# Kernel optimization log

Hardware: AMD Instinct MI355X
Metric: run time of the kernel (lower is better)

## Reference

```python
"""Hybrid bidirectional encoder trunk: 4 interleaved layers (Fourier mixer, windowed GQA with sinks, differential attention, Fourier mixer), each followed by a conv-gated MLP, every sub-layer adaLN-modulated by a per-sequence conditioning vector.

Inputs:
  x_prompt (BATCH, SEQ, D_MODEL), x_sample (DEC_BATCH, DEC_SEQ, D_MODEL)
  c_prompt (BATCH, D_MODEL), c_sample (DEC_BATCH, D_MODEL)
  weights stacked over layers (adaLN, norms, channel mixer) or over the layers of each mixer type.
Outputs: (y_prompt (BATCH, SEQ, D_MODEL), y_sample (DEC_BATCH, DEC_SEQ, D_MODEL)).
"""
import math
import jax, jax.numpy as jnp
from jax import lax

D_MODEL = 1024
BATCH = 2
SEQ = 16384
DEPTH = 4
DEC_BATCH = 32
DEC_SEQ = 2048

N_MIXERS = 3
N_A = (DEPTH + 2) // 3
N_B = (DEPTH + 1) // 3
N_C = DEPTH // 3
FNET_GROUPS = 4
FNET_GROUP_DIM = D_MODEL // FNET_GROUPS
HEAD_DIM = 64
SWA_Q_HEADS = D_MODEL // HEAD_DIM
SWA_KV_HEADS = 4
SWA_GROUP = SWA_Q_HEADS // SWA_KV_HEADS
WINDOW = 128
BLOCK = 128
DIFF_HEADS = D_MODEL // (2 * HEAD_DIM)
D_DIFF = DIFF_HEADS * 2 * HEAD_DIM
D_FF = 2816
CONV_WIDTH = 3
ROPE_THETA = 10000.0
EPS = 1e-6
NEG = -1e30


def rms_norm(x, g):
    xf = x.astype(jnp.float32)
    y = xf * lax.rsqrt(jnp.mean(xf * xf, axis=-1, keepdims=True) + EPS)
    return (y * g.astype(jnp.float32)).astype(x.dtype)


def rope_tables(seq):
    inv = 1.0 / (ROPE_THETA ** (jnp.arange(0, HEAD_DIM, 2, dtype=jnp.float32) / HEAD_DIM))
    ang = jnp.arange(seq, dtype=jnp.float32)[:, None] * inv[None, :]
    return jnp.cos(ang), jnp.sin(ang)


def apply_rope(x, cos, sin):
    half = HEAD_DIM // 2
    shp = (1, cos.shape[0]) + (1,) * (x.ndim - 3) + (half,)
    c = cos.reshape(shp)
    s = sin.reshape(shp)
    xf = x.astype(jnp.float32)
    x1, x2 = xf[..., :half], xf[..., half:]
    return jnp.concatenate([x1 * c - x2 * s, x2 * c + x1 * s], axis=-1).astype(x.dtype)


def fourier_mixer(h, w_o, b_o):
    B, S, D = h.shape
    hg = h.astype(jnp.float32).reshape(B, S, FNET_GROUPS, FNET_GROUP_DIM)
    f = jnp.fft.fftn(hg, axes=(1, 3), norm="ortho").real
    return f.reshape(B, S, D).astype(h.dtype) @ w_o + b_o


def windowed_gqa(h, w_qkv, q_g, k_g, sink, w_o, cos, sin):
    B, S, _ = h.shape
    nq = SWA_Q_HEADS * HEAD_DIM
    nkv = SWA_KV_HEADS * HEAD_DIM
    qkv = h @ w_qkv
    q = qkv[..., :nq].reshape(B, S, SWA_KV_HEADS, SWA_GROUP, HEAD_DIM)
    k = qkv[..., nq:nq + nkv].reshape(B, S, SWA_KV_HEADS, HEAD_DIM)
    v = qkv[..., nq + nkv:].reshape(B, S, SWA_KV_HEADS, HEAD_DIM)
    q = apply_rope(rms_norm(q, q_g), cos, sin)
    k = apply_rope(rms_norm(k, k_g), cos, sin)
    pad = ((0, 0), (BLOCK, BLOCK), (0, 0), (0, 0))
    kp = jnp.pad(k, pad)
    vp = jnp.pad(v, pad)
    nb = S // BLOCK
    qb = jnp.moveaxis(q.reshape(B, nb, BLOCK, SWA_KV_HEADS, SWA_GROUP, HEAD_DIM), 1, 0)
    sink_f = sink.astype(jnp.float32).reshape(SWA_KV_HEADS, SWA_GROUP)[None, :, :, None, None]
    scale = HEAD_DIM ** -0.5

    def block(args):
        n, q_blk = args
        start = n * BLOCK
        k_blk = lax.dynamic_slice_in_dim(kp, start, 3 * BLOCK, axis=1)
        v_blk = lax.dynamic_slice_in_dim(vp, start, 3 * BLOCK, axis=1)
        s = jnp.einsum('bqhgd,bkhd->bhgqk', q_blk, k_blk).astype(jnp.float32) * scale
        qi = start + jnp.arange(BLOCK)
        kj = start - BLOCK + jnp.arange(3 * BLOCK)
        valid = (jnp.abs(qi[:, None] - kj[None, :]) <= WINDOW) & (kj >= 0)[None, :] & (kj < S)[None, :]
        s = jnp.where(valid, s, NEG)
        m = jnp.maximum(jnp.max(s, axis=-1, keepdims=True), sink_f)
        e = jnp.exp(s - m)
        denom = jnp.sum(e, axis=-1, keepdims=True) + jnp.exp(sink_f - m)
        p = (e / denom).astype(v_blk.dtype)
        return jnp.einsum('bhgqk,bkhd->bqhgd', p, v_blk)

    o = lax.map(block, (jnp.arange(nb), qb))
    o = jnp.moveaxis(o, 0, 1).reshape(B, S, nq)
    return o @ w_o


def diff_attention(h, w_qkv, q_g, k_g, lq1, lk1, lq2, lk2, subln_g, w_o, cos, sin, lambda_init):
    B, S, _ = h.shape
    nqk = DIFF_HEADS * 2 * HEAD_DIM
    qkv = h @ w_qkv
    q = qkv[..., :nqk].reshape(B, S, DIFF_HEADS, 2, HEAD_DIM)
    k = qkv[..., nqk:2 * nqk].reshape(B, S, DIFF_HEADS, 2, HEAD_DIM)
    v = qkv[..., 2 * nqk:].reshape(B, S, DIFF_HEADS, 2 * HEAD_DIM)
    q = apply_rope(rms_norm(q, q_g), cos, sin)
    k = apply_rope(rms_norm(k, k_g), cos, sin)
    f32 = jnp.float32
    lam = (jnp.exp(jnp.sum(lq1.astype(f32) * lk1.astype(f32)))
           - jnp.exp(jnp.sum(lq2.astype(f32) * lk2.astype(f32))) + lambda_init)
    nb = S // BLOCK
    qb = jnp.moveaxis(q.reshape(B, nb, BLOCK, DIFF_HEADS, 2, HEAD_DIM), 1, 0)
    scale = HEAD_DIM ** -0.5

    def block(q_blk):
        s = jnp.einsum('bqhcd,bkhcd->bhcqk', q_blk, k).astype(f32) * scale
        p = jax.nn.softmax(s, axis=-1)
        a = (p[:, :, 0] - lam * p[:, :, 1]).astype(v.dtype)
        return jnp.einsum('bhqk,bkhe->bqhe', a, v)

    o = lax.map(block, qb)
    o = jnp.moveaxis(o, 0, 1).reshape(B, S, DIFF_HEADS, 2 * HEAD_DIM)
    o = rms_norm(o, subln_g) * (1.0 - lambda_init)
    return o.reshape(B, S, D_DIFF) @ w_o


def conv_glu_ffn(h, w_gate, w_up, conv_w, conv_b, w_down):
    g = h @ w_gate
    u = h @ w_up
    gp = jnp.pad(g, ((0, 0), (1, 1), (0, 0)))
    g = gp[:, :-2] * conv_w[0] + gp[:, 1:-1] * conv_w[1] + gp[:, 2:] * conv_w[2] + conv_b
    return (jax.nn.silu(g) * u) @ w_down


def _trunk(x, c, p):
    S = x.shape[1]
    cos, sin = rope_tables(S)
    c_act = jax.nn.silu(c)
    for i in range(DEPTH):
        mod = c_act @ p["ada_w"][i] + p["ada_b"][i]
        sh1, sc1, g1, sh2, sc2, g2 = jnp.split(mod[:, None, :], 6, axis=-1)
        h = rms_norm(x, p["norm1_g"][i]) * (1 + sc1) + sh1
        kind, j = i % N_MIXERS, i // N_MIXERS
        if kind == 0:
            y = fourier_mixer(h, p["fnet_w"][j], p["fnet_b"][j])
        elif kind == 1:
            y = windowed_gqa(h, p["swa_w_qkv"][j], p["swa_q_g"][j], p["swa_k_g"][j],
                             p["swa_sink"][j], p["swa_w_o"][j], cos, sin)
        else:
            lambda_init = 0.8 - 0.6 * math.exp(-0.3 * i)
            y = diff_attention(h, p["diff_w_qkv"][j], p["diff_q_g"][j], p["diff_k_g"][j],
                               p["diff_lq1"][j], p["diff_lk1"][j], p["diff_lq2"][j], p["diff_lk2"][j],
                               p["diff_subln_g"][j], p["diff_w_o"][j], cos, sin, lambda_init)
        x = x + g1 * y
        h = rms_norm(x, p["norm2_g"][i]) * (1 + sc2) + sh2
        x = x + g2 * conv_glu_ffn(h, p["ffn_w_gate"][i], p["ffn_w_up"][i], p["ffn_conv_w"][i],
                                  p["ffn_conv_b"][i], p["ffn_w_down"][i])
    return x


def setup_inputs(seed: int = 0) -> dict:
    key = jax.random.key(seed)
    ks = jax.random.split(key, 40)
    cnt = [0]

    def nrm(shape, scale):
        k = ks[cnt[0]]
        cnt[0] += 1
        return jax.random.normal(k, shape, jnp.float32) * scale

    D = D_MODEL
    qkv_swa = (SWA_Q_HEADS + 2 * SWA_KV_HEADS) * HEAD_DIM
    qkv_diff = 3 * D_DIFF
    nq = SWA_Q_HEADS * HEAD_DIM
    return {
        "x_prompt": nrm((BATCH, SEQ, D), 1.0),
        "x_sample": nrm((DEC_BATCH, DEC_SEQ, D), 1.0),
        "c_prompt": nrm((BATCH, D), 1.0),
        "c_sample": nrm((DEC_BATCH, D), 1.0),
        "ada_w": nrm((DEPTH, D, 6 * D), 0.5 * D ** -0.5),
        "ada_b": nrm((DEPTH, 6 * D), 0.02),
        "norm1_g": 1.0 + nrm((DEPTH, D), 0.02),
        "norm2_g": 1.0 + nrm((DEPTH, D), 0.02),
        "fnet_w": nrm((N_A, D, D), D ** -0.5),
        "fnet_b": nrm((N_A, D), 0.02),
        "swa_w_qkv": nrm((N_B, D, qkv_swa), D ** -0.5),
        "swa_q_g": 1.0 + nrm((N_B, HEAD_DIM), 0.02),
        "swa_k_g": 1.0 + nrm((N_B, HEAD_DIM), 0.02),
        "swa_sink": nrm((N_B, SWA_Q_HEADS), 0.5),
        "swa_w_o": nrm((N_B, nq, D), nq ** -0.5),
        "diff_w_qkv": nrm((N_C, D, qkv_diff), D ** -0.5),
        "diff_q_g": 1.0 + nrm((N_C, HEAD_DIM), 0.02),
        "diff_k_g": 1.0 + nrm((N_C, HEAD_DIM), 0.02),
        "diff_lq1": nrm((N_C, HEAD_DIM), 0.1),
        "diff_lk1": nrm((N_C, HEAD_DIM), 0.1),
        "diff_lq2": nrm((N_C, HEAD_DIM), 0.1),
        "diff_lk2": nrm((N_C, HEAD_DIM), 0.1),
        "diff_subln_g": 1.0 + nrm((N_C, 2 * HEAD_DIM), 0.02),
        "diff_w_o": nrm((N_C, D_DIFF, D), D_DIFF ** -0.5),
        "ffn_w_gate": nrm((DEPTH, D, D_FF), D ** -0.5),
        "ffn_w_up": nrm((DEPTH, D, D_FF), D ** -0.5),
        "ffn_conv_w": nrm((DEPTH, CONV_WIDTH, D_FF), CONV_WIDTH ** -0.5),
        "ffn_conv_b": nrm((DEPTH, D_FF), 0.02),
        "ffn_w_down": nrm((DEPTH, D_FF, D), D_FF ** -0.5),
    }


def reference(x_prompt, x_sample, c_prompt, c_sample, ada_w, ada_b, norm1_g, norm2_g,
              fnet_w, fnet_b, swa_w_qkv, swa_q_g, swa_k_g, swa_sink, swa_w_o,
              diff_w_qkv, diff_q_g, diff_k_g, diff_lq1, diff_lk1, diff_lq2, diff_lk2,
              diff_subln_g, diff_w_o, ffn_w_gate, ffn_w_up, ffn_conv_w, ffn_conv_b, ffn_w_down):
    p = {
        "ada_w": ada_w, "ada_b": ada_b, "norm1_g": norm1_g, "norm2_g": norm2_g,
        "fnet_w": fnet_w, "fnet_b": fnet_b,
        "swa_w_qkv": swa_w_qkv, "swa_q_g": swa_q_g, "swa_k_g": swa_k_g,
        "swa_sink": swa_sink, "swa_w_o": swa_w_o,
        "diff_w_qkv": diff_w_qkv, "diff_q_g": diff_q_g, "diff_k_g": diff_k_g,
        "diff_lq1": diff_lq1, "diff_lk1": diff_lk1, "diff_lq2": diff_lq2, "diff_lk2": diff_lk2,
        "diff_subln_g": diff_subln_g, "diff_w_o": diff_w_o,
        "ffn_w_gate": ffn_w_gate, "ffn_w_up": ffn_w_up, "ffn_conv_w": ffn_conv_w,
        "ffn_conv_b": ffn_conv_b, "ffn_w_down": ffn_w_down,
    }
    y_prompt = _trunk(x_prompt, c_prompt, p)
    y_sample = _trunk(x_sample, c_sample, p)
    return (y_prompt, y_sample)
```

## Files before the change

### kernel.hip

```cpp
#include <hip/hip_runtime.h>
#include <hip/hip_cooperative_groups.h>
#include <cstdio>
#include <cstdint>
#include <cmath>
namespace cg = cooperative_groups;

#define LAS __attribute__((address_space(3)))
typedef unsigned short bf16_t;
typedef short bf16x8 __attribute__((ext_vector_type(8)));
typedef short s16x4 __attribute__((ext_vector_type(4)));
typedef float f32x4 __attribute__((ext_vector_type(4)));
typedef float f32x2 __attribute__((ext_vector_type(2)));
typedef float f32x16 __attribute__((ext_vector_type(16)));
typedef unsigned u32x4 __attribute__((ext_vector_type(4)));
typedef unsigned u32x2 __attribute__((ext_vector_type(2)));

constexpr int T = 98304, TP = 32768, SP = 16384, SS = 2048, DM = 1024, FF = 2816, NSEQ = 34;
constexpr float EPS = 1e-6f;
constexpr float LOG2E = 1.4426950408889634f;
constexpr size_t MiB = 1u << 20;
constexpr size_t WS_DC = 1 * MiB, WS_D1 = WS_DC + 262144, WS_D2 = WS_D1 + 131072, WS_TWP = WS_D2 + 131072, WS_TWS = WS_TWP + 131072;
constexpr size_t WS_ROPE = 2 * MiB, WS_MOD = 6 * MiB;
constexpr size_t WS_FNET = 10 * MiB, WS_SWAQKV = 14 * MiB, WS_SWAWO = 17 * MiB, WS_DIFFQKV = 19 * MiB, WS_DIFFWO = 25 * MiB;
constexpr size_t WS_GU = 27 * MiB, GU_STRIDE = (size_t)5632 * 1024 * 2, WS_DOWN = 71 * MiB, DOWN_STRIDE = (size_t)1024 * 2816 * 2;
constexpr size_t WS_HALO = 96 * MiB, WS_H = 130 * MiB, WS_BIG = 322 * MiB, WS_VT = 706 * MiB, WS_END = 898 * MiB;
static_assert(WS_GU + 4 * GU_STRIDE <= WS_DOWN && WS_DOWN + 4 * DOWN_STRIDE <= WS_HALO, "ws map");
static_assert(WS_HALO + (size_t)3072 * 2816 * 4 <= WS_H && WS_H + (size_t)T * 1024 * 2 <= WS_BIG && WS_BIG + (size_t)T * 2048 * 2 <= WS_VT, "ws map");
static_assert(WS_BIG + (size_t)T * FF * 2 <= WS_END && WS_VT + (size_t)T * 1024 * 2 <= WS_END, "ws map");
constexpr int LDS_BYTES = 147456;

__device__ __forceinline__ unsigned cvt_pk_bf16(float lo, float hi) { unsigned r; asm volatile("v_cvt_pk_bf16_f32 %0, %1, %2" : "=v"(r) : "v"(lo), "v"(hi)); return r; }
__device__ __forceinline__ float bf2f(unsigned short b) { return __uint_as_float(((unsigned)b) << 16); }
__device__ __forceinline__ unsigned short f2bf(float f) { return (unsigned short)(cvt_pk_bf16(f, 0.f) & 0xffffu); }
__device__ __forceinline__ int seq_of(int row) { return row < TP ? (row >> 14) : 2 + ((row - TP) >> 11); }
__device__ __forceinline__ int pos_of(int row) { return row < TP ? (row & (SP - 1)) : ((row - TP) & (SS - 1)); }
__device__ __forceinline__ float wave_sum(float v) {
#pragma unroll
    for (int o = 1; o < 64; o <<= 1) v += __shfl_xor(v, o);
    return v;
}

namespace pg8 {
constexpr int BM = 256, BK = 64, HALF = 128, HTB = HALF * BK * 2, STAGE_BYTES = 8 * HTB;
__host__ __device__ __forceinline__ int lds_byte(int r, int c) { const int st = (r >> 4) * 2 + (c >> 5), rr = r & 15, cc = c & 31, ob = rr * 64 + cc * 2; return st * 1024 + (ob ^ (((ob >> 9) & 1) << 5)); }
__host__ __device__ __forceinline__ void stage_rc(int b, int& R, int& C) { const int st = b / 1024, sb = b % 1024, swz = sb ^ (((sb >> 9) & 1) << 5); R = (st >> 1) * 16 + swz / 64; C = (st & 1) * 32 + (swz % 64) / 2; }
__host__ __device__ __forceinline__ int perm32(int rho) { const int n = rho >> 4, i = rho & 15; return 8 * (i >> 2) + 4 * n + (i & 3); }
struct Unit { int pm, pn, z; };
__device__ __forceinline__ void tile_of(int L, int nM, int nN, int& pm, int& pn) {
    const int nwg = nM * nN; int wgid = L;
    { const int q = nwg / 8, r = nwg % 8, xcd = wgid % 8, off = wgid / 8; wgid = (xcd < r ? xcd * (q + 1) : r * (q + 1) + (xcd - r) * q) + off; }
    const int nig = 8 * nN, gid = wgid / nig, fm = gid * 8, gsz = (nM - fm) < 8 ? (nM - fm) : 8;
    pm = fm + ((wgid % nig) % gsz); pn = (wgid % nig) / gsz;
}
template <class P>
__device__ __forceinline__ void gemm_phase(LAS unsigned char* lds, const P& p) {
    int tid = threadIdx.x; asm volatile("" : "+v"(tid));
    const int wid = __builtin_amdgcn_readfirstlane(tid >> 6), lane = tid & 63, wr = wid >> 2, wc = wid & 3, fr = lane & 15, fq = lane >> 4;
    const int K = p.K, nt = K / BK;
    unsigned voffA[2], voffB[2];
#pragma unroll
    for (int i = 0; i < 2; ++i) { int R, C; stage_rc(tid * 16 + i * 8192, R, C); const int Rb = (R & ~31) + perm32(R & 31);
        voffA[i] = p.a_rowoff(R) + (unsigned)C * 2u; voffB[i] = p.b_rowoff(Rb) + (unsigned)C * 2u; }
    const size_t kstep = (size_t)(BK * 2);
    const size_t hstepA = p.a_hstep(), hstepB = p.b_hstep();
    const unsigned ldsw = (unsigned)wid * 1024u;
    const int aoff = lds_byte(wr * 64 + fr, fq * 8), boff = lds_byte(wc * 32 + fr, fq * 8);
#define PG8_SA(b, h) (((b) * 2 + (h)) * HTB)
#define PG8_SB(b, h) ((4 + (b) * 2 + (h)) * HTB)
#define PG8_STAGE(bufoff, gbase, voff) do { _Pragma("unroll") for (int _i = 0; _i < 2; ++_i) \
        __builtin_amdgcn_global_load_lds((const unsigned*)((const char*)(gbase) + (voff)[_i]), (LAS unsigned*)(lds + (bufoff) + ldsw + _i * 8192), 16, 0, 0); } while (0)
#define PG8_LDA(dst, b, h) do { _Pragma("unroll") for (int m = 0; m < 4; ++m) _Pragma("unroll") for (int k = 0; k < 2; ++k) dst[m][k] = *(const LAS bf16x8*)(lds + PG8_SA(b, h) + aoff + m * 2048 + k * 1024); } while (0)
#define PG8_LDB(dst, b, h) do { _Pragma("unroll") for (int n = 0; n < 2; ++n) _Pragma("unroll") for (int k = 0; k < 2; ++k) dst[n][k] = *(const LAS bf16x8*)(lds + PG8_SB(b, h) + boff + n * 2048 + k * 1024); } while (0)
#define PG8_MMA(ai, bj, At, Bt) do { __builtin_amdgcn_s_setprio(1); _Pragma("unroll") for (int m = 0; m < 4; ++m) _Pragma("unroll") for (int n = 0; n < 2; ++n) _Pragma("unroll") for (int k = 0; k < 2; ++k) \
        acc[ai][bj][m][n] = __builtin_amdgcn_mfma_f32_16x16x32_bf16(Bt[n][k], At[m][k], acc[ai][bj][m][n], 0, 0, 0); __builtin_amdgcn_s_setprio(0); } while (0)
#define PG8_WAIT_V(n) asm volatile("s_waitcnt vmcnt(" #n ")" ::: "memory")
#define PG8_WAIT_L(n) asm volatile("s_waitcnt lgkmcnt(" #n ")" ::: "memory")
#define PG8_BAR __builtin_amdgcn_s_barrier()
#define PG8_SCHED __builtin_amdgcn_sched_barrier(0)
    Unit cur, nxt; int ui = 0;
    if (!p.next(0, cur)) return;
    f32x4 acc[2][2][4][2];
#pragma unroll
    for (int a = 0; a < 2; ++a)
#pragma unroll
        for (int b = 0; b < 2; ++b)
#pragma unroll
            for (int m = 0; m < 4; ++m)
#pragma unroll
                for (int n = 0; n < 2; ++n) acc[a][b][m][n] = (f32x4){0.f, 0.f, 0.f, 0.f};
    bf16x8 At[4][2], B0[2][2], B1[2][2];
    const char* cA = p.a_base(cur); const char* cB = p.b_base(cur);
    PG8_STAGE(PG8_SB(0, 0), cB, voffB); PG8_STAGE(PG8_SB(0, 1), cB + hstepB, voffB); PG8_STAGE(PG8_SA(0, 0), cA, voffA); PG8_STAGE(PG8_SA(0, 1), cA + hstepA, voffA);
    if (wr == 1) PG8_BAR;
    PG8_WAIT_V(2); PG8_BAR;
    PG8_STAGE(PG8_SB(1, 0), cB + kstep, voffB); PG8_STAGE(PG8_SA(1, 0), cA + kstep, voffA); PG8_STAGE(PG8_SB(1, 1), cB + hstepB + kstep, voffB);
    PG8_WAIT_V(6); PG8_BAR;
    for (;;) {
        const bool has_next = p.next(ui + 1, nxt);
        const char* nA = has_next ? p.a_base(nxt) : cA; const char* nB = has_next ? p.b_base(nxt) : cB;
        for (int t = 0; t < nt; t += 2) {
            const bool last = (t == nt - 2);
            const char* a1 = cA + (size_t)(t + 1) * kstep;
            const char* a2 = last ? nA : cA + (size_t)(t + 2) * kstep; const char* b2 = last ? nB : cB + (size_t)(t + 2) * kstep;
            const char* a3 = a2 + kstep; const char* b3 = b2 + kstep;
            PG8_LDB(B0, 0, 0); PG8_LDB(B1, 0, 1); PG8_SCHED; PG8_LDA(At, 0, 0); PG8_STAGE(PG8_SA(1, 1), a1 + hstepA, voffA);
            PG8_WAIT_V(8); PG8_WAIT_L(0); PG8_BAR; PG8_MMA(0, 0, At, B0); PG8_MMA(0, 1, At, B1); PG8_BAR; PG8_SCHED;
            PG8_LDA(At, 0, 1); PG8_STAGE(PG8_SB(0, 0), b2, voffB); PG8_STAGE(PG8_SB(0, 1), b2 + hstepB, voffB); PG8_STAGE(PG8_SA(0, 0), a2, voffA);
            PG8_WAIT_V(8); PG8_WAIT_L(0); PG8_BAR; PG8_MMA(1, 0, At, B0); PG8_MMA(1, 1, At, B1); PG8_BAR; PG8_SCHED;
            PG8_LDB(B0, 1, 0); PG8_LDB(B1, 1, 1); PG8_SCHED; PG8_LDA(At, 1, 0); PG8_STAGE(PG8_SA(0, 1), a2 + hstepA, voffA);
            PG8_WAIT_V(8); PG8_WAIT_L(0); PG8_BAR; PG8_MMA(0, 0, At, B0); PG8_MMA(0, 1, At, B1); PG8_BAR; PG8_SCHED;
            PG8_LDA(At, 1, 1); PG8_STAGE(PG8_SB(1, 0), b3, voffB); PG8_STAGE(PG8_SB(1, 1), b3 + hstepB, voffB); PG8_STAGE(PG8_SA(1, 0), a3, voffA);
            PG8_WAIT_V(8); PG8_WAIT_L(0); PG8_BAR; PG8_MMA(1, 0, At, B0); PG8_MMA(1, 1, At, B1); PG8_BAR; PG8_SCHED;
        }
        if (wr == 0) PG8_BAR;
        { int fr_ = fr, fq_ = fq; asm volatile("" : "+v"(fr_), "+v"(fq_)); p.epi(acc, cur, wr, wc, fr_, fq_); }
        if (!has_next) break;
#pragma unroll
        for (int a = 0; a < 2; ++a)
#pragma unroll
            for (int b = 0; b < 2; ++b)
#pragma unroll
                for (int m = 0; m < 4; ++m)
#pragma unroll
                    for (int n = 0; n < 2; ++n) acc[a][b][m][n] = (f32x4){0.f, 0.f, 0.f, 0.f};
        cur = nxt; cA = nA; cB = nB; ++ui;
        if (wr == 1) PG8_BAR;
    }
    PG8_WAIT_V(0);
    PG8_BAR;
#undef PG8_SA
#undef PG8_SB
#undef PG8_STAGE
#undef PG8_LDA
#undef PG8_LDB
#undef PG8_MMA
#undef PG8_WAIT_V
#undef PG8_WAIT_L
#undef PG8_BAR
#undef PG8_SCHED
}
typedef f32x4 Acc[2][2][4][2];
__device__ __forceinline__ void store_tile_bf16(Acc& acc, bf16_t* base, size_t ldc, int wr, int wc, int fr, int fq) {
#pragma unroll
    for (int ai = 0; ai < 2; ++ai)
#pragma unroll
        for (int m = 0; m < 4; ++m) { bf16_t* rowp = base + (size_t)(ai * HALF + wr * 64 + m * 16 + fr) * ldc + wc * 32 + 8 * fq;
#pragma unroll
            for (int bj = 0; bj < 2; ++bj) { const f32x4 v0 = acc[ai][bj][m][0], v1 = acc[ai][bj][m][1]; u32x4 w;
                w.x = cvt_pk_bf16(v0[0], v0[1]); w.y = cvt_pk_bf16(v0[2], v0[3]); w.z = cvt_pk_bf16(v1[0], v1[1]); w.w = cvt_pk_bf16(v1[2], v1[3]);
                *(u32x4*)(rowp + bj * HALF) = w; } }
}
}
using pg8::Unit; using pg8::Acc; using pg8::tile_of;

struct ProbQKV {
    int K; const char* H; const char* W; int nqk, nv; bf16_t* QKout; int ldq; bf16_t* VTout; int G, c;
    __device__ __forceinline__ unsigned a_rowoff(int R) const { return (unsigned)R * 2048u; }
    __device__ __forceinline__ unsigned b_rowoff(int R) const { return (unsigned)R * 2048u; }
    __device__ __forceinline__ size_t a_hstep() const { return (size_t)128 * 2048; }
    __device__ __forceinline__ size_t b_hstep() const { return (size_t)128 * 2048; }
    __device__ __forceinline__ bool next(int i, Unit& u) const { long L = (long)i * G + c; const int n0 = 384 * nqk, n1 = 384 * nv;
        if (L < n0) { u.z = 0; tile_of((int)L, 384, nqk, u.pm, u.pn); return true; } L -= n0;
        if (L < n1) { u.z = 1; tile_of((int)L, nv, 384, u.pm, u.pn); return true; } return false; }
    __device__ __forceinline__ const char* a_base(const Unit& u) const { return u.z == 0 ? H + (size_t)u.pm * 256 * 2048 : W + (size_t)(nqk * 256 + u.pm * 256) * 2048; }
    __device__ __forceinline__ const char* b_base(const Unit& u) const { return u.z == 0 ? W + (size_t)u.pn * 256 * 2048 : H + (size_t)u.pn * 256 * 2048; }
    __device__ __forceinline__ void epi(Acc& acc, const Unit& u, int wr, int wc, int fr, int fq) const {
        bf16_t* base; size_t ldc;
        if (u.z == 0) { ldc = (size_t)ldq; base = QKout + (size_t)u.pm * 256 * ldc + u.pn * 256; } else { ldc = (size_t)T; base = VTout + (size_t)u.pm * 256 * ldc + u.pn * 256; }
        pg8::store_tile_bf16(acc, base, ldc, wr, wc, fr, fq);
    }
};
struct ProbResid {
    int K; const char* A; unsigned a_pitch; const char* W; const float* xin0; const float* xin1; float* out; const float* gate; const float* bias; int G, c;
    __device__ __forceinline__ unsigned a_rowoff(int R) const { return (unsigned)R * a_pitch; }
    __device__ __forceinline__ unsigned b_rowoff(int R) const { return (unsigned)R * (unsigned)(K * 2); }
    __device__ __forceinline__ size_t a_hstep() const { return (size_t)128 * a_pitch; }
    __device__ __forceinline__ size_t b_hstep() const { return (size_t)128 * K * 2; }
    __device__ __forceinline__ bool next(int i, Unit& u) const { const long L = (long)i * G + c; if (L >= 1536) return false; u.z = 0; tile_of((int)L, 384, 4, u.pm, u.pn); return true; }
    __device__ __forceinline__ const char* a_base(const Unit& u) const { return A + (size_t)u.pm * 256 * a_pitch; }
    __device__ __forceinline__ const char* b_base(const Unit& u) const { return W + (size_t)u.pn * 256 * K * 2; }
    __device__ __forceinline__ void epi(Acc& acc, const Unit& u, int wr, int wc, int fr, int fq) const {
        const int row0 = u.pm * 256; const float* gp = gate + (size_t)seq_of(row0) * 6144;
#pragma unroll
        for (int bj = 0; bj < 2; ++bj) { const int col = u.pn * 256 + bj * 128 + wc * 32 + 8 * fq;
            const f32x4 g0 = *(const f32x4*)(gp + col), g1 = *(const f32x4*)(gp + col + 4);
            f32x4 b0 = (f32x4){0.f, 0.f, 0.f, 0.f}, b1 = b0; if (bias) { b0 = *(const f32x4*)(bias + col); b1 = *(const f32x4*)(bias + col + 4); }
#pragma unroll
            for (int ai = 0; ai < 2; ++ai)
#pragma unroll
                for (int m = 0; m < 4; ++m) { const int row = row0 + ai * 128 + wr * 64 + m * 16 + fr;
                    const float* xs = (row < TP ? xin0 + (size_t)row * 1024 : xin1 + (size_t)(row - TP) * 1024) + col;
                    const f32x4 x0 = *(const f32x4*)xs, x1 = *(const f32x4*)(xs + 4);
                    float* op = out + (size_t)row * 1024 + col;
                    *(f32x4*)op = x0 + g0 * (acc[ai][bj][m][0] + b0); *(f32x4*)(op + 4) = x1 + g1 * (acc[ai][bj][m][1] + b1); } }
    }
};
struct ProbHalo {
    int K; const char* H; const char* W; float* Gh; int G, c;
    __device__ __forceinline__ unsigned a_rowoff(int R) const { return (unsigned)(64 * (R >> 1) + 63 * (R & 1)) * 2048u; }
    __device__ __forceinline__ unsigned b_rowoff(int R) const { return (unsigned)R * 2048u; }
    __device__ __forceinline__ size_t a_hstep() const { return (size_t)4096 * 2048; }
    __device__ __forceinline__ size_t b_hstep() const { return (size_t)256 * 2048; }
    __device__ __forceinline__ bool next(int i, Unit& u) const { const long L = (long)i * G + c; if (L >= 132) return false; u.z = 0; u.pm = (int)(L % 12); u.pn = (int)(L / 12); return true; }
    __device__ __forceinline__ const char* a_base(const Unit& u) const { return H + (size_t)u.pm * 8192 * 2048; }
    __device__ __forceinline__ const char* b_base(const Unit& u) const { return W + (size_t)u.pn * 512 * 2048; }
    __device__ __forceinline__ void epi(Acc& acc, const Unit& u, int wr, int wc, int fr, int fq) const {
#pragma unroll
        for (int ai = 0; ai < 2; ++ai)
#pragma unroll
            for (int m = 0; m < 4; ++m) { float* rp = Gh + (size_t)(u.pm * 256 + ai * 128 + wr * 64 + m * 16 + fr) * FF + u.pn * 256 + wc * 32 + 8 * fq;
#pragma unroll
                for (int bj = 0; bj < 2; ++bj) { *(f32x4*)(rp + bj * 128) = acc[ai][bj][m][0]; *(f32x4*)(rp + bj * 128 + 4) = acc[ai][bj][m][1]; } }
    }
};
struct ProbGateUp {
    int K; const char* H; const char* W; const float* Gh; const float* cw; const float* cb; bf16_t* act; int G, c;
    __device__ __forceinline__ unsigned a_rowoff(int R) const { return (unsigned)R * 2048u; }
    __device__ __forceinline__ unsigned b_rowoff(int R) const { return (unsigned)R * 2048u; }
    __device__ __forceinline__ size_t a_hstep() const { return (size_t)128 * 2048; }
    __device__ __forceinline__ size_t b_hstep() const { return (size_t)128 * 2048; }
    __device__ __forceinline__ bool next(int i, Unit& u) const { const long L = (long)i * G + c; if (L >= 384 * 22) return false; u.z = 0; tile_of((int)L, 384, 22, u.pm, u.pn); return true; }
    __device__ __forceinline__ const char* a_base(const Unit& u) const { return H + (size_t)u.pm * 256 * 2048; }
    __device__ __forceinline__ const char* b_base(const Unit& u) const { return W + (size_t)u.pn * 256 * 2048; }
    __device__ __forceinline__ void epi(Acc& acc, const Unit& u, int wr, int wc, int fr, int fq) const {
        const int lane = threadIdx.x & 63;
        const int colb = u.pn * 128 + wc * 32 + 8 * fq;
        float w0[8], w1[8], w2[8], bb[8];
#pragma unroll
        for (int q = 0; q < 2; ++q) { const f32x4 a = *(const f32x4*)(cw + colb + 4 * q), b = *(const f32x4*)(cw + FF + colb + 4 * q), cc = *(const f32x4*)(cw + 2 * FF + colb + 4 * q), d = *(const f32x4*)(cb + colb + 4 * q);
#pragma unroll
            for (int j = 0; j < 4; ++j) { w0[4 * q + j] = a[j]; w1[4 * q + j] = b[j]; w2[4 * q + j] = cc[j]; bb[4 * q + j] = d[j]; } }
        const int src_up = (fr == 0) ? lane + 15 : lane - 1, src_dn = (fr == 15) ? lane - 15 : lane + 1;
#pragma unroll
        for (int ai = 0; ai < 2; ++ai) {
            const int blk = u.pm * 4 + ai * 2 + wr;
            const bool first = blk < 512 ? ((blk & 255) == 0) : (((blk - 512) & 31) == 0);
            const bool lastb = blk < 512 ? ((blk & 255) == 255) : (((blk - 512) & 31) == 31);
            float hp[8], hn[8];
#pragma unroll
            for (int q = 0; q < 2; ++q) { f32x4 a = (f32x4){0.f, 0.f, 0.f, 0.f}, b = a;
                if (!first) a = *(const f32x4*)(Gh + (size_t)(2 * (blk - 1) + 1) * FF + colb + 4 * q);
                if (!lastb) b = *(const f32x4*)(Gh + (size_t)(2 * (blk + 1)) * FF + colb + 4 * q);
#pragma unroll
                for (int j = 0; j < 4; ++j) { hp[4 * q + j] = a[j]; hn[4 * q + j] = b[j]; } }
#pragma unroll
            for (int n = 0; n < 2; ++n)
#pragma unroll
                for (int j = 0; j < 4; ++j) { const int cidx = 4 * n + j; float rup[4], rdn[4];
#pragma unroll
                    for (int m = 0; m < 4; ++m) { const float gv = acc[ai][0][m][n][j]; rup[m] = __shfl(gv, src_up); rdn[m] = __shfl(gv, src_dn); }
#pragma unroll
                    for (int m = 0; m < 4; ++m) {
                        const float prev = (fr == 0) ? (m == 0 ? hp[cidx] : rup[m == 0 ? 0 : m - 1]) : rup[m];
                        const float nextv = (fr == 15) ? (m == 3 ? hn[cidx] : rdn[m == 3 ? 3 : m + 1]) : rdn[m];
                        const float cv = w0[cidx] * prev + w1[cidx] * acc[ai][0][m][n][j] + w2[cidx] * nextv + bb[cidx];
                        const float sg = __builtin_amdgcn_rcpf(1.0f + __expf(-cv));
                        acc[ai][0][m][n][j] = cv * sg * acc[ai][1][m][n][j]; } }
#pragma unroll
            for (int m = 0; m < 4; ++m) { const int row = u.pm * 256 + ai * 128 + wr * 64 + m * 16 + fr; const f32x4 v0 = acc[ai][0][m][0], v1 = acc[ai][0][m][1]; u32x4 w;
                w.x = cvt_pk_bf16(v0[0], v0[1]); w.y = cvt_pk_bf16(v0[2], v0[3]); w.z = cvt_pk_bf16(v1[0], v1[1]); w.w = cvt_pk_bf16(v1[2], v1[3]);
                *(u32x4*)(act + (size_t)row * FF + colb) = w; }
        }
    }
};
struct ProbF0 {
    int K; const char* Dc; const char* H; bf16_t* ZT; int part; int G, c;
    __device__ __forceinline__ unsigned a_rowoff(int R) const { return (unsigned)R * 512u; }
    __device__ __forceinline__ unsigned b_rowoff(int R) const { return (unsigned)R * (part == 0 ? 128u * 2048u : 16u * 2048u); }
    __device__ __forceinline__ size_t a_hstep() const { return (size_t)128 * 512; }
    __device__ __forceinline__ size_t b_hstep() const { return (size_t)2048; }
    __device__ __forceinline__ bool next(int i, Unit& u) const { const long L = (long)i * G + c; const int nct = part == 0 ? 128 : 256; if (L >= 8 * nct) return false;
        u.pn = (int)(L / 8); u.pm = (int)(L & 1); u.z = (int)((L >> 1) & 3); return true; }
    __device__ __forceinline__ const char* a_base(const Unit& u) const { return Dc + (size_t)u.pm * 256 * 512; }
    __device__ __forceinline__ const char* b_base(const Unit& u) const {
        const int ct = u.pn; const int tok = part == 0 ? (ct >> 6) * SP + 2 * (ct & 63) : TP + (ct >> 3) * SS + 2 * (ct & 7);
        return H + (size_t)tok * 2048 + u.z * 512; }
    __device__ __forceinline__ void epi(Acc& acc, const Unit& u, int wr, int wc, int fr, int fq) const {
        const int jb0 = (part == 0 ? 0 : 256) + 2 * u.pn;
#pragma unroll
        for (int ai = 0; ai < 2; ++ai)
#pragma unroll
            for (int m = 0; m < 4; ++m) { const int kc = ai * 128 + wr * 64 + m * 16 + fr; bf16_t* rp = ZT + (size_t)(u.z * 256 + kc) * (2 * T) + u.pm * 128 + wc * 32 + 8 * fq;
#pragma unroll
                for (int bj = 0; bj < 2; ++bj) { const f32x4 v0 = acc[ai][bj][m][0], v1 = acc[ai][bj][m][1]; u32x4 w;
                    w.x = cvt_pk_bf16(v0[0], v0[1]); w.y = cvt_pk_bf16(v0[2], v0[3]); w.z = cvt_pk_bf16(v1[0], v1[1]); w.w = cvt_pk_bf16(v1[2], v1[3]);
                    *(u32x4*)(rp + (size_t)(jb0 + bj) * 256) = w; } }
    }
};
struct ProbF1 {
    int K; const char* D1; bf16_t* ZT; const f32x2* TWp; const f32x2* TWs; int G, c;
    __device__ __forceinline__ unsigned a_rowoff(int R) const { return (unsigned)R * 512u; }
    __device__ __forceinline__ unsigned b_rowoff(int R) const { return (unsigned)R * 512u; }
    __device__ __forceinline__ size_t a_hstep() const { return (size_t)128 * 512; }
    __device__ __forceinline__ size_t b_hstep() const { return (size_t)128 * 512; }
    __device__ __forceinline__ bool next(int i, Unit& u) const { const long L = (long)i * G + c; if (L >= 3072) return false; u.pm = 0; u.pn = (int)(L / 3); u.z = (int)(L % 3); return true; }
    __device__ __forceinline__ const char* a_base(const Unit&) const { return D1; }
    __device__ __forceinline__ const char* b_base(const Unit& u) const { return (const char*)ZT + ((size_t)u.pn * (2 * T) + (size_t)u.z * 65536) * 2; }
    __device__ __forceinline__ void epi(Acc& acc, const Unit& u, int wr, int wc, int fr, int fq) const {
        bf16_t* reg = ZT + (size_t)u.pn * (2 * T) + (size_t)u.z * 65536;
#pragma unroll
        for (int m = 0; m < 4; ++m) { const int k1 = wr * 64 + m * 16 + fr;
#pragma unroll
            for (int bj = 0; bj < 2; ++bj) {
                int n2b; size_t off; const f32x2* tw;
                if (u.z == 0) { n2b = wc * 32 + 8 * fq; tw = TWp + k1 * 128 + n2b; off = (size_t)((k1 * 2 + bj) * 2) * 128 + n2b; }
                else { n2b = 8 * (fq & 1); const int blo = 8 * bj + 2 * wc + (fq >> 1); tw = TWs + k1 * 16 + n2b; off = (size_t)((k1 * 16 + blo) * 2) * 16 + n2b; }
                const int ro_stride = (u.z == 0) ? 128 : 16;
                float re[8], im[8];
#pragma unroll
                for (int n = 0; n < 2; ++n)
#pragma unroll
                    for (int j = 0; j < 4; ++j) { const f32x2 t = tw[4 * n + j]; const float a = acc[0][bj][m][n][j], b = acc[1][bj][m][n][j];
                        re[4 * n + j] = a * t.x + b * t.y; im[4 * n + j] = b * t.x - a * t.y; }
                u32x4 wre, wim;
                wre.x = cvt_pk_bf16(re[0], re[1]); wre.y = cvt_pk_bf16(re[2], re[3]); wre.z = cvt_pk_bf16(re[4], re[5]); wre.w = cvt_pk_bf16(re[6], re[7]);
                wim.x = cvt_pk_bf16(im[0], im[1]); wim.y = cvt_pk_bf16(im[2], im[3]); wim.z = cvt_pk_bf16(im[4], im[5]); wim.w = cvt_pk_bf16(im[6], im[7]);
                *(u32x4*)(reg + off) = wre; *(u32x4*)(reg + off + ro_stride) = wim; asm volatile("" ::: "memory"); } }
    }
};
struct ProbF2p {
    int K; const char* D2; const char* ZT; bf16_t* F; int G, c;
    __device__ __forceinline__ unsigned a_rowoff(int R) const { return (unsigned)R * 512u; }
    __device__ __forceinline__ unsigned b_rowoff(int R) const { return (unsigned)R * (unsigned)(2 * T * 2); }
    __device__ __forceinline__ size_t a_hstep() const { return (size_t)128 * 512; }
    __device__ __forceinline__ size_t b_hstep() const { return (size_t)128 * (2 * T * 2); }
    __device__ __forceinline__ bool next(int i, Unit& u) const { const long L = (long)i * G + c; if (L >= 1024) return false; u.pm = 0; u.pn = (int)(L >> 2); u.z = (int)(L & 3); return true; }
    __device__ __forceinline__ const char* a_base(const Unit&) const { return D2; }
    __device__ __forceinline__ const char* b_base(const Unit& u) const { return ZT + (size_t)u.z * 256 * (2 * T * 2) + (size_t)u.pn * 512; }
    __device__ __forceinline__ void epi(Acc& acc, const Unit& u, int wr, int wc, int fr, int fq) const {
        const int k1 = u.pn >> 1, b = u.pn & 1;
#pragma unroll
        for (int m = 0; m < 4; ++m) { const int k2 = wr * 64 + m * 16 + fr; bf16_t* rp = F + (size_t)(b * SP + k1 + 128 * k2) * 1024 + u.z * 256 + wc * 32 + 8 * fq;
#pragma unroll
            for (int bj = 0; bj < 2; ++bj) { const f32x4 v0 = acc[0][bj][m][0], v1 = acc[0][bj][m][1]; u32x4 w;
                w.x = cvt_pk_bf16(v0[0], v0[1]); w.y = cvt_pk_bf16(v0[2], v0[3]); w.z = cvt_pk_bf16(v1[0], v1[1]); w.w = cvt_pk_bf16(v1[2], v1[3]);
                *(u32x4*)(rp + bj * 128) = w; } }
    }
};

__device__ __forceinline__ int crow(int r, int hi) { return (r & 3) + 8 * (r >> 2) + 4 * hi; }
struct AttnArgs {
    const bf16_t* QK; int ldq;
    const bf16_t* VT;
    bf16_t* O;
    int seq0, S, qpos0;
    int qcol0, kcol, vrow0, ocol0;
    int kt_lo, kt_hi;
    float sink2a, sink2b;
    float lam, post;
    const float* subg;
};
template <int MODE>
__device__ __forceinline__ void attn_unit(unsigned char* lds, const AttnArgs& a) {
    constexpr int KW = MODE == 0 ? 64 : 128, DV = MODE == 0 ? 64 : 128, NDB = DV / 32, KPB = (KW + 8) * 2, VPB = 144, NLD = MODE == 0 ? 1 : 2;
    int tid = threadIdx.x; asm volatile("" : "+v"(tid));
    const int lane = tid & 63, r32 = lane & 31, hi = lane >> 5; const int wid = __builtin_amdgcn_readfirstlane(tid >> 6), wg = wid >> 2, wq = wid & 3;
    unsigned char* Ks = lds; unsigned char* Vs = lds + 64 * KPB;
    const int qrow = a.seq0 + a.qpos0 + wq * 32 + r32;
    bf16x8 qr[4];
    { const bf16_t* qp = a.QK + (size_t)qrow * a.ldq + a.qcol0 + wg * 64 + hi * 8;
#pragma unroll
      for (int d0 = 0; d0 < 4; ++d0) qr[d0] = *(const bf16x8*)(qp + d0 * 16); }
    const int coff = MODE == 0 ? 0 : wg * 64;
    f32x16 o[NDB];
#pragma unroll
    for (int i = 0; i < NDB; ++i)
#pragma unroll
        for (int r = 0; r < 16; ++r) o[i][r] = 0.f;
    float mrun = -1e30f, lrun = 0.f;
    u32x4 kreg[NLD], vreg[NLD];
    const int NT = a.kt_hi - a.kt_lo;
    auto prefetch = [&](int kt) {
        const int kp0 = kt * 64;
#pragma unroll
        for (int i = 0; i < NLD; ++i) { const int idx = tid + 512 * i;
            if (MODE == 0) { const int key = idx >> 3, ch = idx & 7; kreg[i] = *(const u32x4*)(a.QK + (size_t)(a.seq0 + kp0 + key) * a.ldq + a.kcol + ch * 8); }
            else { const int key = idx >> 4, ch = idx & 15; kreg[i] = *(const u32x4*)(a.QK + (size_t)(a.seq0 + kp0 + key) * a.ldq + a.kcol + ch * 8); }
            const int d = idx >> 3, ch = idx & 7; vreg[i] = *(const u32x4*)(a.VT + (size_t)(a.vrow0 + d) * T + a.seq0 + kp0 + ch * 8); }
    };
    prefetch(a.kt_lo);
    for (int t = 0; t < NT; ++t) {
        __syncthreads();
#pragma unroll
        for (int i = 0; i < NLD; ++i) { const int idx = tid + 512 * i;
            if (MODE == 0) { const int key = idx >> 3, ch = idx & 7; *(u32x4*)(Ks + key * KPB + ch * 16) = kreg[i]; }
            else { const int key = idx >> 4, ch = idx & 15; *(u32x4*)(Ks + key * KPB + ch * 16) = kreg[i]; }
            const int d = idx >> 3, ch = idx & 7; *(u32x4*)(Vs + d * VPB + ch * 16) = vreg[i]; }
        __syncthreads();
        if (t + 1 < NT) prefetch(a.kt_lo + t + 1);
        const int kp0 = (a.kt_lo + t) * 64;
        f32x16 s[2];
#pragma unroll
        for (int kb = 0; kb < 2; ++kb) {
#pragma unroll
            for (int r = 0; r < 16; ++r) s[kb][r] = 0.f;
#pragma unroll
            for (int d0 = 0; d0 < 4; ++d0) { const bf16x8 kf = *(const bf16x8*)(Ks + (32 * kb + r32) * KPB + (coff + 16 * d0 + 8 * hi) * 2);
                s[kb] = __builtin_amdgcn_mfma_f32_32x32x16_bf16(kf, qr[d0], s[kb], 0, 0, 0); }
        }
        if (MODE == 0) { const int qi = a.qpos0 + wq * 32 + r32;
#pragma unroll
            for (int kb = 0; kb < 2; ++kb)
#pragma unroll
                for (int r = 0; r < 16; ++r) { const int dlt = qi - (kp0 + 32 * kb + crow(r, hi)); if (dlt > 128 || dlt < -128) s[kb][r] = -INFINITY; } }
        float mx = s[0][0];
#pragma unroll
        for (int r = 1; r < 16; ++r) mx = fmaxf(mx, s[0][r]);
#pragma unroll
        for (int r = 0; r < 16; ++r) mx = fmaxf(mx, s[1][r]);
        mx = fmaxf(mx, __shfl_xor(mx, 32));
        const float mnew = fmaxf(mrun, mx), alpha = __builtin_amdgcn_exp2f(mrun - mnew); mrun = mnew;
        float ps = 0.f;
#pragma unroll
        for (int kb = 0; kb < 2; ++kb)
#pragma unroll
            for (int r = 0; r < 16; ++r) { const float pv = __builtin_amdgcn_exp2f(s[kb][r] - mnew); s[kb][r] = pv; ps += pv; }
        lrun = lrun * alpha + ps;
#pragma unroll
        for (int i = 0; i < NDB; ++i)
#pragma unroll
            for (int r = 0; r < 16; ++r) o[i][r] *= alpha;
        bf16x8 pk[2][2];
#pragma unroll
        for (int kb = 0; kb < 2; ++kb)
#pragma unroll
            for (int kg = 0; kg < 2; ++kg) { u32x4 w; w.x = cvt_pk_bf16(s[kb][8 * kg + 0], s[kb][8 * kg + 1]); w.y = cvt_pk_bf16(s[kb][8 * kg + 2], s[kb][8 * kg + 3]);
                w.z = cvt_pk_bf16(s[kb][8 * kg + 4], s[kb][8 * kg + 5]); w.w = cvt_pk_bf16(s[kb][8 * kg + 6], s[kb][8 * kg + 7]); pk[kb][kg] = __builtin_bit_cast(bf16x8, w); }
#pragma unroll
        for (int i = 0; i < NDB; ++i)
#pragma unroll
            for (int kb = 0; kb < 2; ++kb)
#pragma unroll
                for (int kg = 0; kg < 2; ++kg) { const unsigned char* vp = Vs + (32 * i + r32) * VPB + (32 * kb + 16 * kg + 4 * hi) * 2;
                    const s16x4 lo = *(const s16x4*)vp, h4 = *(const s16x4*)(vp + 16);
                    const bf16x8 vf = (bf16x8){lo[0], lo[1], lo[2], lo[3], h4[0], h4[1], h4[2], h4[3]};
                    o[i] = __builtin_amdgcn_mfma_f32_32x32x16_bf16(vf, pk[kb][kg], o[i], 0, 0, 0); }
    }
    const float ltot = lrun + __shfl_xor(lrun, 32);
    if (MODE == 0) {
        const float sk = wg == 0 ? a.sink2a : a.sink2b; const float mf = fmaxf(mrun, sk), al = __builtin_amdgcn_exp2f(mrun - mf);
        const float inv = al / (ltot * al + __builtin_amdgcn_exp2f(sk - mf));
        bf16_t* op = a.O + (size_t)qrow * 1024 + a.ocol0 + wg * 64 + 4 * hi;
#pragma unroll
        for (int i = 0; i < NDB; ++i)
#pragma unroll
            for (int rq = 0; rq < 4; ++rq) { u32x2 w; w.x = cvt_pk_bf16(o[i][4 * rq] * inv, o[i][4 * rq + 1] * inv); w.y = cvt_pk_bf16(o[i][4 * rq + 2] * inv, o[i][4 * rq + 3] * inv);
                *(u32x2*)(op + 32 * i + 8 * rq) = w; }
    } else {
        const float inv = 1.0f / ltot;
        float* X = (float*)lds;
        __syncthreads();
        if (wg == 1) {
#pragma unroll
            for (int i = 0; i < NDB; ++i)
#pragma unroll
                for (int rq = 0; rq < 4; ++rq) *(f32x4*)(X + (wq * 32 + r32) * 132 + 32 * i + 8 * rq + 4 * hi) = (f32x4){o[i][4 * rq] * inv, o[i][4 * rq + 1] * inv, o[i][4 * rq + 2] * inv, o[i][4 * rq + 3] * inv};
        }
        __syncthreads();
        if (wg == 0) {
            float ss = 0.f;
#pragma unroll
            for (int i = 0; i < NDB; ++i)
#pragma unroll
                for (int rq = 0; rq < 4; ++rq) { const f32x4 x1 = *(const f32x4*)(X + (wq * 32 + r32) * 132 + 32 * i + 8 * rq + 4 * hi);
#pragma unroll
                    for (int j = 0; j < 4; ++j) { const float v = o[i][4 * rq + j] * inv - a.lam * x1[j]; o[i][4 * rq + j] = v; ss += v * v; } }
            ss += __shfl_xor(ss, 32);
            const float rs = rsqrtf(ss * (1.0f / 128.0f) + EPS) * a.post;
            bf16_t* op = a.O + (size_t)qrow * 1024 + a.ocol0 + 4 * hi;
#pragma unroll
            for (int i = 0; i < NDB; ++i)
#pragma unroll
                for (int rq = 0; rq < 4; ++rq) { const f32x4 g = *(const f32x4*)(a.subg + 32 * i + 8 * rq + 4 * hi); u32x2 w;
                    w.x = cvt_pk_bf16(o[i][4 * rq] * rs * g[0], o[i][4 * rq + 1] * rs * g[1]); w.y = cvt_pk_bf16(o[i][4 * rq + 2] * rs * g[2], o[i][4 * rq + 3] * rs * g[3]);
                    *(u32x2*)(op + 32 * i + 8 * rq) = w; }
        }
    }
}

__device__ __forceinline__ void transpose_item(const float* W, int K, int N, bf16_t* WT, int mode, float* scr, int item, int lane) {
    const int nblk = N / 32, kb = item / nblk, nb = item % nblk, k0 = 64 * kb, n0 = 32 * nb;
    const int drow = mode == 0 ? n0 : ((n0 >> 7) * 256 + (n0 & 127) + (mode == 2 ? 128 : 0));
#pragma unroll 8
    for (int i = 0; i < 32; ++i) { const int kk = 2 * i + (lane >> 5); scr[kk * 33 + (lane & 31)] = W[(size_t)(k0 + kk) * N + n0 + (lane & 31)]; }
    __builtin_amdgcn_fence(__ATOMIC_ACQ_REL, "wavefront"); asm volatile("s_waitcnt lgkmcnt(0)" ::: "memory");
    const int cc = lane & 7;
#pragma unroll
    for (int j = 0; j < 4; ++j) { const int n = (lane >> 3) + 8 * j; const float* s = scr + (8 * cc) * 33 + n;
        u32x4 o; o.x = cvt_pk_bf16(s[0 * 33], s[1 * 33]); o.y = cvt_pk_bf16(s[2 * 33], s[3 * 33]); o.z = cvt_pk_bf16(s[4 * 33], s[5 * 33]); o.w = cvt_pk_bf16(s[6 * 33], s[7 * 33]);
        *(u32x4*)(WT + (size_t)(drow + n) * K + k0 + 8 * cc) = o; }
    asm volatile("s_waitcnt lgkmcnt(0)" ::: "memory"); __builtin_amdgcn_fence(__ATOMIC_ACQ_REL, "wavefront");
}
__device__ __forceinline__ void prep_phase(const float* x0, const float* x1, const float* g, const float* modl, int shc, int scc, bf16_t* Hh, int gw, int ngw, int lane) {
    asm volatile("" : "+v"(lane));
    for (int row = gw; row < T; row += ngw) {
        const float* xr = (row < TP ? x0 + (size_t)row * 1024 : x1 + (size_t)(row - TP) * 1024);
        const float* mp = modl + (size_t)seq_of(row) * 6144;
        f32x4 v[4]; float s = 0.f;
#pragma unroll
        for (int j = 0; j < 4; ++j) { v[j] = *(const f32x4*)(xr + 4 * lane + 256 * j); s += (v[j][0] * v[j][0] + v[j][1] * v[j][1]) + (v[j][2] * v[j][2] + v[j][3] * v[j][3]); }
        const float rs = rsqrtf(wave_sum(s) * (1.0f / 1024.0f) + EPS);
#pragma unroll
        for (int j = 0; j < 4; ++j) { const int cidx = 4 * lane + 256 * j; const f32x4 gg = *(const f32x4*)(g + cidx), sc = *(const f32x4*)(mp + scc * 1024 + cidx), sh = *(const f32x4*)(mp + shc * 1024 + cidx);
            const f32x4 y = v[j] * rs * gg * (sc + 1.0f) + sh; u32x2 w; w.x = cvt_pk_bf16(y[0], y[1]); w.y = cvt_pk_bf16(y[2], y[3]);
            *(u32x2*)(Hh + (size_t)row * 1024 + cidx) = w; }
    }
}
__device__ __forceinline__ void qkpost_phase(bf16_t* QK, int ldq, int nq_heads, int nk_heads, const float* qg, const float* kg, const f32x2* RT, int gw, int ngw, int lane) {
    asm volatile("" : "+v"(lane));
    const float gq = qg[lane] * (0.125f * LOG2E), gk = kg[lane];
    for (int row = gw; row < T; row += ngw) {
        const f32x2 cs = RT[(size_t)pos_of(row) * 32 + (lane & 31)];
        bf16_t* rp = QK + (size_t)row * ldq + lane;
        for (int h = 0; h < nq_heads + nk_heads; ++h) {
            const float x = bf2f(rp[h * 64]);
            const float ss = wave_sum(x * x);
            const float y = x * rsqrtf(ss * (1.0f / 64.0f) + EPS) * (h < nq_heads ? gq : gk);
            const float pr = __shfl_xor(y, 32);
            const float ov = lane < 32 ? (y * cs.x - pr * cs.y) : (y * cs.x + pr * cs.y);
            rp[h * 64] = f2bf(ov);
        }
    }
}

#ifndef PHASES
#define PHASES 0xFFFFFF
#endif
#define EN(b) ((PHASES >> (b)) & 1)
struct Args { const float* in[29]; float* out; unsigned char* ws; };

__global__ void __launch_bounds__(512, 2) fwd_kernel(Args args) {
    extern __shared__ __attribute__((aligned(16))) unsigned char lds[];
    cg::grid_group grid = cg::this_grid();
    const int tid = threadIdx.x, lane = tid & 63, wave = __builtin_amdgcn_readfirstlane(tid >> 6);
    const int G = gridDim.x, bx = blockIdx.x;
    const int vcu = (G % 8 == 0) ? (bx % 8) * (G / 8) + bx / 8 : bx;
    const int gw = vcu * 8 + wave, ngw = G * 8;
    const __attribute__((address_space(4))) Args* ap = (const __attribute__((address_space(4))) Args*)__builtin_amdgcn_kernarg_segment_ptr();
    asm volatile("" : "+s"(ap));
    unsigned char* ws = ap->ws;
    LAS unsigned char* lds3 = (LAS unsigned char*)lds;
#define mod ((float*)(ws + WS_MOD))
#define Hh ((bf16_t*)(ws + WS_H))
#define BIG ((bf16_t*)(ws + WS_BIG))
#define VTB ((bf16_t*)(ws + WS_VT))
#define Gh ((float*)(ws + WS_HALO))
#define RT ((const f32x2*)(ws + WS_ROPE))
#define OPQ() asm volatile("" : "+s"(ws), "+s"(out), "+s"(ap))
    float* out = ap->out;

    if (EN(0)) {
        float* cact = (float*)lds;
        for (int idx = tid; idx < NSEQ * 1024; idx += 512) { const int b = idx >> 10, k = idx & 1023; const float cv = b < 2 ? ap->in[2][b * 1024 + k] : ap->in[3][(b - 2) * 1024 + k];
            cact[idx] = cv * __builtin_amdgcn_rcpf(1.0f + __expf(-cv)); }
        __syncthreads();
        for (int item = bx + G * wave; item < 384; item += G * 8) {
            const int li = item / 96, n = (item % 96) * 64 + lane;
            const float* wp = ap->in[4] + (size_t)li * 1024 * 6144 + n;
            float acc[NSEQ];
#pragma unroll
            for (int b = 0; b < NSEQ; ++b) acc[b] = 0.f;
            for (int k4 = 0; k4 < 256; ++k4) {
                const float w0 = wp[(size_t)(4 * k4) * 6144], w1 = wp[(size_t)(4 * k4 + 1) * 6144], w2 = wp[(size_t)(4 * k4 + 2) * 6144], w3 = wp[(size_t)(4 * k4 + 3) * 6144];
#pragma unroll
                for (int b = 0; b < NSEQ; ++b) { const f32x4 cv = *(const f32x4*)(cact + b * 1024 + 4 * k4); acc[b] += (cv[0] * w0 + cv[1] * w1) + (cv[2] * w2 + cv[3] * w3); }
            }
            const float bias = ap->in[5][li * 6144 + n];
#pragma unroll
            for (int b = 0; b < NSEQ; ++b) mod[(size_t)(li * NSEQ + b) * 6144 + n] = acc[b] + bias;
        }
        __syncthreads();
        float* scr = (float*)(lds + wave * 16384);
        for (int mi = 0; mi < 18; ++mi) {
            const float* W; int K, N, mode = 0; bf16_t* WT;
            if (mi < 2) { W = ap->in[8] + (size_t)mi * 1024 * 1024; K = 1024; N = 1024; WT = (bf16_t*)(ws + WS_FNET) + (size_t)mi * 1024 * 1024; }
            else if (mi == 2) { W = ap->in[10]; K = 1024; N = 1536; WT = (bf16_t*)(ws + WS_SWAQKV); }
            else if (mi == 3) { W = ap->in[14]; K = 1024; N = 1024; WT = (bf16_t*)(ws + WS_SWAWO); }
            else if (mi == 4) { W = ap->in[15]; K = 1024; N = 3072; WT = (bf16_t*)(ws + WS_DIFFQKV); }
            else if (mi == 5) { W = ap->in[23]; K = 1024; N = 1024; WT = (bf16_t*)(ws + WS_DIFFWO); }
            else if (mi < 10) { const int l = mi - 6; W = ap->in[24] + (size_t)l * 1024 * FF; K = 1024; N = FF; WT = (bf16_t*)(ws + WS_GU + l * GU_STRIDE); mode = 1; }
            else if (mi < 14) { const int l = mi - 10; W = ap->in[25] + (size_t)l * 1024 * FF; K = 1024; N = FF; WT = (bf16_t*)(ws + WS_GU + l * GU_STRIDE); mode = 2; }
            else { const int l = mi - 14; W = ap->in[28] + (size_t)l * FF * 1024; K = FF; N = 1024; WT = (bf16_t*)(ws + WS_DOWN + l * DOWN_STRIDE); }
            const int nitems = (K / 64) * (N / 32);
            for (int it = gw; it < nitems; it += ngw) transpose_item(W, K, N, WT, mode, scr, it, lane);
        }
        const int gt = vcu * 512 + tid, ngt = G * 512;
        bf16_t* Dc = (bf16_t*)(ws + WS_DC); bf16_t* D1 = (bf16_t*)(ws + WS_D1); bf16_t* D2 = (bf16_t*)(ws + WS_D2);
        f32x2* TWp = (f32x2*)(ws + WS_TWP); f32x2* TWs = (f32x2*)(ws + WS_TWS); f32x2* RTw = (f32x2*)(ws + WS_ROPE);
        for (int e = gt; e < 512 * 256; e += ngt) { const int r = e >> 8, cc = e & 255, ri = r >> 8, kc = r & 255; const float rev = (float)((cc * kc) & 255) * (1.0f / 256.0f);
            const float v = ri == 0 ? __builtin_amdgcn_cosf(rev) : -__builtin_amdgcn_sinf(rev); Dc[e] = f2bf(v * 0.0625f); }
        const float r128 = 0.08838834764831845f;
        for (int e = gt; e < 256 * 256; e += ngt) { const int r = e >> 8, cc = e & 255, ro = r >> 7, k1 = r & 127, ri = cc >> 7, n1 = cc & 127; const float rev = (float)((n1 * k1) & 127) * (1.0f / 128.0f);
            const float cs = __builtin_amdgcn_cosf(rev), sn = __builtin_amdgcn_sinf(rev);
            const float v = ro == 0 ? (ri == 0 ? cs : sn) : (ri == 0 ? -sn : cs); D1[e] = f2bf(v * r128);
            const float v2 = ro == 0 ? (ri == 0 ? cs : sn) : 0.f; D2[e] = f2bf(v2 * r128); }
        for (int e = gt; e < 128 * 128; e += ngt) { const int k1 = e >> 7, n2 = e & 127; const float rev = (float)(n2 * k1) * (1.0f / 16384.0f); TWp[e] = (f32x2){__builtin_amdgcn_cosf(rev), __builtin_amdgcn_sinf(rev)}; }
        for (int e = gt; e < 128 * 16; e += ngt) { const int k1 = e >> 4, n2 = e & 15; const float rev = (float)(n2 * k1) * (1.0f / 2048.0f); TWs[e] = (f32x2){__builtin_amdgcn_cosf(rev), __builtin_amdgcn_sinf(rev)}; }
        for (int e = gt; e < SP * 32; e += ngt) { const int pos = e >> 5, i = e & 31; double iv = 1.0; if (i & 1) iv *= 0.7498942093324559; if (i & 2) iv *= 0.5623413251903491; if (i & 4) iv *= 0.31622776601683794; if (i & 8) iv *= 0.1; if (i & 16) iv *= 0.01;
            double rv = (double)pos * iv * 0.15915494309189535; rv -= floor(rv); const float rev = (float)rv;
            RTw[e] = (f32x2){__builtin_amdgcn_cosf(rev), __builtin_amdgcn_sinf(rev)}; }
    }
    grid.sync(); OPQ();

    for (int layer = 0; layer < 4; ++layer) {
        const int kind = layer % 3, jm = layer / 3;
        const float* modl = mod + (size_t)layer * NSEQ * 6144;
        const float* xs0 = layer == 0 ? ap->in[0] : out; const float* xs1 = layer == 0 ? ap->in[1] : out + (size_t)TP * 1024;
        if (EN(1)) prep_phase(xs0, xs1, ap->in[6] + layer * 1024, modl, 0, 1, Hh, gw, ngw, lane);
        grid.sync(); OPQ();
        const char* wo_w; const float* wo_b = nullptr;
        if (kind == 0) {
            for (int part = 0; part < 2; ++part) { ProbF0 p{256, (const char*)(ws + WS_DC), (const char*)Hh, BIG, part, G, bx}; if (EN(2)) pg8::gemm_phase(lds3, p); }
            grid.sync(); OPQ();
            { ProbF1 p{256, (const char*)(ws + WS_D1), BIG, (const f32x2*)(ws + WS_TWP), (const f32x2*)(ws + WS_TWS), G, bx}; if (EN(3)) pg8::gemm_phase(lds3, p); }
            grid.sync(); OPQ();
            { ProbF2p p{256, (const char*)(ws + WS_D2), (const char*)BIG, Hh, G, bx}; if (EN(4)) pg8::gemm_phase(lds3, p); }
            if (EN(5)) {
                constexpr float C16[16] = {1.f, 0.9238795325112867f, 0.7071067811865476f, 0.3826834323650898f, 0.f, -0.3826834323650898f, -0.7071067811865476f, -0.9238795325112867f,
                                           -1.f, -0.9238795325112867f, -0.7071067811865476f, -0.3826834323650898f, 0.f, 0.3826834323650898f, 0.7071067811865476f, 0.9238795325112867f};
                int tid2 = tid; asm volatile("" : "+v"(tid2));
                const int gt = vcu * 512 + tid2, ngt = G * 512;
                for (int it = gt; it < 128 * 32 * 1024; it += ngt) {
                    const int cch = it & 1023, b = (it >> 10) & 31, k1 = it >> 15;
                    const bf16_t* src = BIG + (size_t)cch * (2 * T) + 65536 + (size_t)(b >> 4) * 65536 + (size_t)(k1 * 16 + (b & 15)) * 32;
                    float yr[16], yi[16];
#pragma unroll
                    for (int q = 0; q < 4; ++q) { const u32x4 w = *(const u32x4*)(src + 8 * q);
#pragma unroll
                        for (int e = 0; e < 4; ++e) { const float lo = __uint_as_float(w[e] << 16), hv = __uint_as_float(w[e] & 0xffff0000u);
                            if (q < 2) { yr[8 * q + 2 * e] = lo; yr[8 * q + 2 * e + 1] = hv; } else { yi[8 * (q - 2) + 2 * e] = lo; yi[8 * (q - 2) + 2 * e + 1] = hv; } } }
                    bf16_t* dst = Hh + (size_t)(TP + b * SS + k1) * 1024 + cch;
#pragma unroll
                    for (int k2 = 0; k2 < 16; ++k2) { float acc = 0.f;
#pragma unroll
                        for (int n2 = 0; n2 < 16; ++n2) { const int mm = (n2 * k2) & 15; acc += yr[n2] * C16[mm] + yi[n2] * C16[(mm + 12) & 15]; }
                        dst[(size_t)(128 * k2) * 1024] = f2bf(acc * 0.25f); }
                }
            }
            grid.sync(); OPQ();
            wo_w = (const char*)(ws + WS_FNET + (size_t)jm * 1024 * 1024 * 2); wo_b = ap->in[9] + jm * 1024;
        } else if (kind == 1) {
            { ProbQKV p{1024, (const char*)Hh, (const char*)(ws + WS_SWAQKV), 5, 1, BIG, 1280, VTB, G, bx}; if (EN(6)) pg8::gemm_phase(lds3, p); }
            grid.sync(); OPQ();
            if (EN(7)) qkpost_phase(BIG, 1280, 16, 4, ap->in[11], ap->in[12], RT, gw, ngw, lane);
            grid.sync(); OPQ();
            {
                AttnArgs a; a.QK = BIG; a.ldq = 1280; a.VT = VTB; a.O = Hh; a.lam = 0.f; a.post = 0.f; a.subg = nullptr;
                for (int ph = 0; ph < 2; ++ph) {
                    const int NU = ph == 0 ? 2048 : 4096, nqb = ph == 0 ? 128 : 16;
                    const int u0 = (int)((long)NU * vcu / G), u1 = (int)((long)NU * (vcu + 1) / G);
                    for (int u = u0; u < u1; ++u) {
                        const int gp = u & 1, n = (u >> 1) % nqb, bk = (u >> 1) / nqb, kvh = bk & 3, b = bk >> 2;
                        a.S = ph == 0 ? SP : SS; a.seq0 = ph == 0 ? b * SP : TP + b * SS; a.qpos0 = n * 128;
                        const int hd0 = kvh * 4 + gp * 2;
                        a.qcol0 = hd0 * 64; a.kcol = 1024 + kvh * 64; a.vrow0 = kvh * 64; a.ocol0 = hd0 * 64;
                        const int lo = a.qpos0 - 128 < 0 ? 0 : a.qpos0 - 128, hi_ = a.qpos0 + 256 > a.S ? a.S : a.qpos0 + 256;
                        a.kt_lo = lo >> 6; a.kt_hi = hi_ >> 6;
                        a.sink2a = ap->in[13][hd0] * LOG2E; a.sink2b = ap->in[13][hd0 + 1] * LOG2E;
                        if (EN(8)) attn_unit<0>(lds, a);
                    }
                }
            }
            grid.sync(); OPQ();
            wo_w = (const char*)(ws + WS_SWAWO);
        } else {
            { ProbQKV p{1024, (const char*)Hh, (const char*)(ws + WS_DIFFQKV), 8, 4, BIG, 2048, VTB, G, bx}; if (EN(6)) pg8::gemm_phase(lds3, p); }
            grid.sync(); OPQ();
            if (EN(7)) qkpost_phase(BIG, 2048, 16, 16, ap->in[16], ap->in[17], RT, gw, ngw, lane);
            grid.sync(); OPQ();
            {
                float d1 = 0.f, d2 = 0.f;
                for (int i = 0; i < 64; ++i) { d1 += ap->in[18][i] * ap->in[19][i]; d2 += ap->in[20][i] * ap->in[21][i]; }
                const float lambda_init = 0.8f - 0.6f * 0.5488116360940264f;
                AttnArgs a; a.QK = BIG; a.ldq = 2048; a.VT = VTB; a.O = Hh; a.lam = __expf(d1) - __expf(d2) + lambda_init; a.post = 1.0f - lambda_init; a.subg = ap->in[22];
                a.sink2a = 0.f; a.sink2b = 0.f;
                for (int ph = 0; ph < 2; ++ph) {
                    const int NU = ph == 0 ? 2048 : 4096, nqb = ph == 0 ? 128 : 16;
                    const int u0 = (int)((long)NU * vcu / G), u1 = (int)((long)NU * (vcu + 1) / G);
                    for (int u = u0; u < u1; ++u) {
                        const int qb = u % nqb, pr = u / nqb, h = pr & 7, b = pr >> 3;
                        a.S = ph == 0 ? SP : SS; a.seq0 = ph == 0 ? b * SP : TP + b * SS; a.qpos0 = qb * 128;
                        a.qcol0 = h * 128; a.kcol = 1024 + h * 128; a.vrow0 = h * 128; a.ocol0 = h * 128;
                        a.kt_lo = 0; a.kt_hi = a.S >> 6;
                        if (EN(9)) attn_unit<1>(lds, a);
                    }
                }
            }
            grid.sync(); OPQ();
            wo_w = (const char*)(ws + WS_DIFFWO);
        }
        { ProbResid p{1024, (const char*)Hh, 2048u, wo_w, xs0, xs1, out, modl + 2 * 1024, wo_b, G, bx}; if (EN(10)) pg8::gemm_phase(lds3, p); }
        grid.sync(); OPQ();
        if (EN(1)) prep_phase(out, out + (size_t)TP * 1024, ap->in[7] + layer * 1024, modl, 3, 4, Hh, gw, ngw, lane);
        grid.sync(); OPQ();
        const char* gu = (const char*)(ws + WS_GU + layer * GU_STRIDE);
        { ProbHalo p{1024, (const char*)Hh, gu, Gh, G, bx}; if (EN(11)) pg8::gemm_phase(lds3, p); }
        grid.sync(); OPQ();
        { ProbGateUp p{1024, (const char*)Hh, gu, Gh, ap->in[26] + (size_t)layer * 3 * FF, ap->in[27] + (size_t)layer * FF, BIG, G, bx}; if (EN(12)) pg8::gemm_phase(lds3, p); }
        grid.sync(); OPQ();
        { ProbResid p{FF, (const char*)BIG, (unsigned)(FF * 2), (const char*)(ws + WS_DOWN + layer * DOWN_STRIDE), out, out + (size_t)TP * 1024, out, modl + 5 * 1024, nullptr, G, bx}; if (EN(13)) pg8::gemm_phase(lds3, p); }
        if (layer < 3) { grid.sync(); OPQ(); }
    }
}

extern "C" void kernel_launch(void* const* d_in, const int* in_sizes, int n_in, void* d_out, int out_size, void* d_ws, size_t ws_size, hipStream_t stream) {
    static int grid = 0;
    if (grid == 0) {
        if (n_in != 29 || ws_size < WS_END) { fprintf(stderr, "kernel_launch: unexpected problem (n_in %d, ws %zu)\n", n_in, ws_size); grid = -1; return; }
        int dev = 0, cus = 0, per_cu = 0;
        hipGetDevice(&dev); hipDeviceGetAttribute(&cus, hipDeviceAttributeMultiprocessorCount, dev);
        hipFuncSetAttribute((const void*)fwd_kernel, hipFuncAttributeMaxDynamicSharedMemorySize, LDS_BYTES);
        if (hipOccupancyMaxActiveBlocksPerMultiprocessor(&per_cu, (const void*)fwd_kernel, 512, LDS_BYTES) != hipSuccess || per_cu < 1) per_cu = 1;
        (void)hipGetLastError();
        grid = cus * 1;
    }
    if (grid < 0) return;
    Args a{};
    for (int i = 0; i < 29; ++i) a.in[i] = (const float*)d_in[i];
    a.out = (float*)d_out; a.ws = (unsigned char*)d_ws;
    void* kargs[] = {&a};
    hipError_t e = hipLaunchCooperativeKernel((const void*)fwd_kernel, dim3(grid), dim3(512), kargs, LDS_BYTES, stream);
    if (e != hipSuccess) fprintf(stderr, "cooperative launch failed: %s (grid %d)\n", hipGetErrorString(e), grid);
}
```

Baseline: 19.46 ms.

## Software-pipeline attention with double-buffered LDS, lazy rescale, and hierarchical XCD grid barrier

Rebuilds the attention inner loop as a two-stage software pipeline. K and V tiles are double-buffered in LDS, the QK MFMAs of one tile overlap the PV MFMAs and exp of the previous tile, and there is one __syncthreads per step. The running-max rescale now fires only when the max grows by more than 8 (log2 domain). Cooperative grid.sync is replaced by a custom two-level per-XCD atomic barrier, with a workspace memset each launch and global address-space pointer casts. These aim to cut sync and latency overhead, at the cost of a hand-written barrier with timeout escape paths and a lazy-rescale numerics change.

After: 17.51 ms. 1.11x faster.

```diff
diff --git a/kernel.hip b/kernel.hip
--- a/kernel.hip
+++ b/kernel.hip
@@ -3,9 +3,11 @@
 #include <cstdio>
 #include <cstdint>
 #include <cmath>
+#include <type_traits>
 namespace cg = cooperative_groups;
 
 #define LAS __attribute__((address_space(3)))
+#define GAS __attribute__((address_space(1)))
 typedef unsigned short bf16_t;
 typedef short bf16x8 __attribute__((ext_vector_type(8)));
 typedef short s16x4 __attribute__((ext_vector_type(4)));
@@ -353,92 +355,125 @@
 template <int MODE>
 __device__ __forceinline__ void attn_unit(unsigned char* lds, const AttnArgs& a) {
     constexpr int KW = MODE == 0 ? 64 : 128, DV = MODE == 0 ? 64 : 128, NDB = DV / 32, KPB = (KW + 8) * 2, VPB = 144, NLD = MODE == 0 ? 1 : 2;
+    constexpr int KBUF = 64 * KPB, VBUF = DV * VPB;
     int tid = threadIdx.x; asm volatile("" : "+v"(tid));
     const int lane = tid & 63, r32 = lane & 31, hi = lane >> 5; const int wid = __builtin_amdgcn_readfirstlane(tid >> 6), wg = wid >> 2, wq = wid & 3;
-    unsigned char* Ks = lds; unsigned char* Vs = lds + 64 * KPB;
     const int qrow = a.seq0 + a.qpos0 + wq * 32 + r32;
     bf16x8 qr[4];
     { const bf16_t* qp = a.QK + (size_t)qrow * a.ldq + a.qcol0 + wg * 64 + hi * 8;
 #pragma unroll
       for (int d0 = 0; d0 < 4; ++d0) qr[d0] = *(const bf16x8*)(qp + d0 * 16); }
     const int coff = MODE == 0 ? 0 : wg * 64;
+    const int qi = a.qpos0 + wq * 32 + r32;
     f32x16 o[NDB];
 #pragma unroll
     for (int i = 0; i < NDB; ++i)
 #pragma unroll
         for (int r = 0; r < 16; ++r) o[i][r] = 0.f;
-    float mrun = -1e30f, lrun = 0.f;
+    float mref = -1e30f, lrun = 0.f;
     u32x4 kreg[NLD], vreg[NLD];
     const int NT = a.kt_hi - a.kt_lo;
-    auto prefetch = [&](int kt) {
-        const int kp0 = kt * 64;
-#pragma unroll
-        for (int i = 0; i < NLD; ++i) { const int idx = tid + 512 * i;
-            if (MODE == 0) { const int key = idx >> 3, ch = idx & 7; kreg[i] = *(const u32x4*)(a.QK + (size_t)(a.seq0 + kp0 + key) * a.ldq + a.kcol + ch * 8); }
-            else { const int key = idx >> 4, ch = idx & 15; kreg[i] = *(const u32x4*)(a.QK + (size_t)(a.seq0 + kp0 + key) * a.ldq + a.kcol + ch * 8); }
-            const int d = idx >> 3, ch = idx & 7; vreg[i] = *(const u32x4*)(a.VT + (size_t)(a.vrow0 + d) * T + a.seq0 + kp0 + ch * 8); }
+    auto gload_k = [&](int kt) {
+#pragma unroll
+        for (int i = 0; i < NLD; ++i) { const int idx = tid + 512 * i; const int key = MODE == 0 ? idx >> 3 : idx >> 4, ch = MODE == 0 ? idx & 7 : idx & 15;
+            kreg[i] = *(const u32x4*)(a.QK + (size_t)(a.seq0 + kt * 64 + key) * a.ldq + a.kcol + ch * 8); } };
+    auto gload_v = [&](int kt) {
+#pragma unroll
+        for (int i = 0; i < NLD; ++i) { const int idx = tid + 512 * i; const int d = idx >> 3, ch = idx & 7;
+            vreg[i] = *(const u32x4*)(a.VT + (size_t)(a.vrow0 + d) * T + a.seq0 + kt * 64 + ch * 8); } };
+    auto st_k = [&](int buf) {
+#pragma unroll
+        for (int i = 0; i < NLD; ++i) { const int idx = tid + 512 * i; const int key = MODE == 0 ? idx >> 3 : idx >> 4, ch = MODE == 0 ? idx & 7 : idx & 15;
+            *(u32x4*)(lds + buf * KBUF + key * KPB + ch * 16) = kreg[i]; } };
+    auto st_v = [&](int buf) {
+#pragma unroll
+        for (int i = 0; i < NLD; ++i) { const int idx = tid + 512 * i; const int d = idx >> 3, ch = idx & 7;
+            unsigned char* dp = lds + 2 * KBUF + buf * VBUF + d * VPB + (ch >> 1) * 32 + (ch & 1) * 8; *(u32x2*)dp = (u32x2){vreg[i].x, vreg[i].y}; *(u32x2*)(dp + 16) = (u32x2){vreg[i].z, vreg[i].w}; } };
+    auto stepf = [&](int t, auto HASQK_, auto HASPV_, f32x16 (&p)[2], f32x16 (&s)[2]) {
+        constexpr bool HASQK = decltype(HASQK_)::value, HASPV = decltype(HASPV_)::value;
+        if (t + 1 < NT) gload_k(a.kt_lo + t + 1);
+        if (t < NT) gload_v(a.kt_lo + t);
+        const unsigned char* Ks = lds + (t & 1) * KBUF + r32 * KPB + (coff + 8 * hi) * 2;
+        const unsigned char* Vs = lds + 2 * KBUF + ((t + 1) & 1) * VBUF + r32 * VPB + 16 * hi;
+        const f32x16 zz = (f32x16){0.f, 0.f, 0.f, 0.f, 0.f, 0.f, 0.f, 0.f, 0.f, 0.f, 0.f, 0.f, 0.f, 0.f, 0.f, 0.f};
+        bf16x8 kf[8]; bf16x8 pk[2][2]; u32x4 pw[2][2];
+        if (HASQK) {
+#pragma unroll
+            for (int j = 0; j < 3; ++j) kf[j] = *(const bf16x8*)(Ks + (j >> 2) * 32 * KPB + (j & 3) * 32);
+        }
+        float sum0 = 0.f, sum1 = 0.f;
+#pragma unroll
+        for (int j = 0; j < 8; ++j) {
+            if (HASQK) { if (j + 3 < 8) kf[j + 3] = *(const bf16x8*)(Ks + ((j + 3) >> 2) * 32 * KPB + ((j + 3) & 3) * 32);
+                s[j >> 2] = __builtin_amdgcn_mfma_f32_32x32x16_bf16(kf[j], qr[j & 3], (j & 3) == 0 ? zz : s[j >> 2], 0, 0, 0); }
+            if (HASPV) { const int kb = j >> 2, e = (4 * j) & 15;
+                sum0 += p[kb][e] + p[kb][e + 2]; sum1 += p[kb][e + 1] + p[kb][e + 3];
+                const unsigned w0 = cvt_pk_bf16(p[kb][e], p[kb][e + 1]), w1 = cvt_pk_bf16(p[kb][e + 2], p[kb][e + 3]);
+                if ((j & 1) == 0) { pw[kb][(j >> 1) & 1].x = w0; pw[kb][(j >> 1) & 1].y = w1; } else { pw[kb][(j >> 1) & 1].z = w0; pw[kb][(j >> 1) & 1].w = w1; } }
+            __builtin_amdgcn_sched_barrier(0);
+        }
+        if (HASPV) { lrun += sum0 + sum1;
+#pragma unroll
+            for (int kb = 0; kb < 2; ++kb)
+#pragma unroll
+                for (int kg = 0; kg < 2; ++kg) pk[kb][kg] = __builtin_bit_cast(bf16x8, pw[kb][kg]); }
+        bool resc = false; float alpha = 1.f;
+        if (HASQK) {
+            if (MODE == 0) { const int kp0 = (a.kt_lo + t) * 64;
+#pragma unroll
+                for (int kb = 0; kb < 2; ++kb)
+#pragma unroll
+                    for (int r = 0; r < 16; ++r) { const int dlt = qi - (kp0 + 32 * kb + crow(r, hi)); if (dlt > 128 || dlt < -128) s[kb][r] = -INFINITY; } }
+            float m0 = fmaxf(fmaxf(s[0][0], s[0][1]), s[1][0]), m1 = fmaxf(fmaxf(s[0][2], s[0][3]), s[1][1]); m0 = fmaxf(fmaxf(m0, s[1][2]), s[1][3]);
+#pragma unroll
+            for (int r = 4; r < 16; r += 4) { m0 = fmaxf(fmaxf(m0, s[0][r]), s[0][r + 1]); m1 = fmaxf(fmaxf(m1, s[0][r + 2]), s[0][r + 3]); m0 = fmaxf(fmaxf(m0, s[1][r]), s[1][r + 1]); m1 = fmaxf(fmaxf(m1, s[1][r + 2]), s[1][r + 3]); }
+            float rm = fmaxf(m0, m1); rm = fmaxf(rm, __shfl_xor(rm, 32));
+            resc = __any(rm - mref > 8.0f);
+            if (resc) { const float mnew = fmaxf(mref, rm); alpha = __builtin_amdgcn_exp2f(mref - mnew); mref = mnew; }
+        }
+        __builtin_amdgcn_sched_barrier(0);
+        constexpr int NPV = 4 * NDB, EPG = 32 / NPV;
+        if (HASPV) {
+            bf16x8 vf[NPV];
+            auto vread = [&](int jj) { const int i = jj >> 2, kb = (jj >> 1) & 1, kg = jj & 1; vf[jj] = *(const bf16x8*)(Vs + 32 * i * VPB + (32 * kb + 16 * kg) * 2); };
+            vread(0); vread(1); vread(2);
+#pragma unroll
+            for (int jj = 0; jj < NPV; ++jj) {
+                if (jj + 3 < NPV) vread(jj + 3);
+                o[jj >> 2] = __builtin_amdgcn_mfma_f32_32x32x16_bf16(vf[jj], pk[(jj >> 1) & 1][jj & 1], o[jj >> 2], 0, 0, 0);
+                if (HASQK) {
+#pragma unroll
+                    for (int q = 0; q < EPG; ++q) { const int e = jj * EPG + q; s[e >> 4][e & 15] = __builtin_amdgcn_exp2f(s[e >> 4][e & 15] - mref); }
+                    asm volatile("" : "+v"(s[(jj * EPG) >> 4])); }
+                __builtin_amdgcn_sched_barrier(0);
+            }
+        } else if (HASQK) {
+#pragma unroll
+            for (int e = 0; e < 32; ++e) s[e >> 4][e & 15] = __builtin_amdgcn_exp2f(s[e >> 4][e & 15] - mref);
+        }
+        if (resc) { lrun *= alpha;
+#pragma unroll
+            for (int i = 0; i < NDB; ++i)
+#pragma unroll
+                for (int r = 0; r < 16; ++r) o[i][r] *= alpha; }
+        if (t + 1 < NT) st_k((t + 1) & 1);
+        if (t < NT) st_v(t & 1);
+        __syncthreads();
     };
-    prefetch(a.kt_lo);
-    for (int t = 0; t < NT; ++t) {
-        __syncthreads();
-#pragma unroll
-        for (int i = 0; i < NLD; ++i) { const int idx = tid + 512 * i;
-            if (MODE == 0) { const int key = idx >> 3, ch = idx & 7; *(u32x4*)(Ks + key * KPB + ch * 16) = kreg[i]; }
-            else { const int key = idx >> 4, ch = idx & 15; *(u32x4*)(Ks + key * KPB + ch * 16) = kreg[i]; }
-            const int d = idx >> 3, ch = idx & 7; *(u32x4*)(Vs + d * VPB + ch * 16) = vreg[i]; }
-        __syncthreads();
-        if (t + 1 < NT) prefetch(a.kt_lo + t + 1);
-        const int kp0 = (a.kt_lo + t) * 64;
-        f32x16 s[2];
-#pragma unroll
-        for (int kb = 0; kb < 2; ++kb) {
-#pragma unroll
-            for (int r = 0; r < 16; ++r) s[kb][r] = 0.f;
-#pragma unroll
-            for (int d0 = 0; d0 < 4; ++d0) { const bf16x8 kf = *(const bf16x8*)(Ks + (32 * kb + r32) * KPB + (coff + 16 * d0 + 8 * hi) * 2);
-                s[kb] = __builtin_amdgcn_mfma_f32_32x32x16_bf16(kf, qr[d0], s[kb], 0, 0, 0); }
-        }
-        if (MODE == 0) { const int qi = a.qpos0 + wq * 32 + r32;
-#pragma unroll
-            for (int kb = 0; kb < 2; ++kb)
-#pragma unroll
-                for (int r = 0; r < 16; ++r) { const int dlt = qi - (kp0 + 32 * kb + crow(r, hi)); if (dlt > 128 || dlt < -128) s[kb][r] = -INFINITY; } }
-        float mx = s[0][0];
-#pragma unroll
-        for (int r = 1; r < 16; ++r) mx = fmaxf(mx, s[0][r]);
-#pragma unroll
-        for (int r = 0; r < 16; ++r) mx = fmaxf(mx, s[1][r]);
-        mx = fmaxf(mx, __shfl_xor(mx, 32));
-        const float mnew = fmaxf(mrun, mx), alpha = __builtin_amdgcn_exp2f(mrun - mnew); mrun = mnew;
-        float ps = 0.f;
-#pragma unroll
-        for (int kb = 0; kb < 2; ++kb)
-#pragma unroll
-            for (int r = 0; r < 16; ++r) { const float pv = __builtin_amdgcn_exp2f(s[kb][r] - mnew); s[kb][r] = pv; ps += pv; }
-        lrun = lrun * alpha + ps;
-#pragma unroll
-        for (int i = 0; i < NDB; ++i)
-#pragma unroll
-            for (int r = 0; r < 16; ++r) o[i][r] *= alpha;
-        bf16x8 pk[2][2];
-#pragma unroll
-        for (int kb = 0; kb < 2; ++kb)
-#pragma unroll
-            for (int kg = 0; kg < 2; ++kg) { u32x4 w; w.x = cvt_pk_bf16(s[kb][8 * kg + 0], s[kb][8 * kg + 1]); w.y = cvt_pk_bf16(s[kb][8 * kg + 2], s[kb][8 * kg + 3]);
-                w.z = cvt_pk_bf16(s[kb][8 * kg + 4], s[kb][8 * kg + 5]); w.w = cvt_pk_bf16(s[kb][8 * kg + 6], s[kb][8 * kg + 7]); pk[kb][kg] = __builtin_bit_cast(bf16x8, w); }
-#pragma unroll
-        for (int i = 0; i < NDB; ++i)
-#pragma unroll
-            for (int kb = 0; kb < 2; ++kb)
-#pragma unroll
-                for (int kg = 0; kg < 2; ++kg) { const unsigned char* vp = Vs + (32 * i + r32) * VPB + (32 * kb + 16 * kg + 4 * hi) * 2;
-                    const s16x4 lo = *(const s16x4*)vp, h4 = *(const s16x4*)(vp + 16);
-                    const bf16x8 vf = (bf16x8){lo[0], lo[1], lo[2], lo[3], h4[0], h4[1], h4[2], h4[3]};
-                    o[i] = __builtin_amdgcn_mfma_f32_32x32x16_bf16(vf, pk[kb][kg], o[i], 0, 0, 0); }
+    __syncthreads();
+    gload_k(a.kt_lo); st_k(0);
+    __syncthreads();
+    f32x16 sA[2], sB[2];
+    {
+        const std::true_type TT{}; const std::false_type FF_{};
+        stepf(0, TT, FF_, sB, sA);
+        for (int t = 1; t < NT - 1; t += 2) { stepf(t, TT, TT, sA, sB); stepf(t + 1, TT, TT, sB, sA); }
+        stepf(NT - 1, TT, TT, sA, sB);
+        stepf(NT, FF_, TT, sB, sA);
     }
     const float ltot = lrun + __shfl_xor(lrun, 32);
     if (MODE == 0) {
-        const float sk = wg == 0 ? a.sink2a : a.sink2b; const float mf = fmaxf(mrun, sk), al = __builtin_amdgcn_exp2f(mrun - mf);
+        const float sk = wg == 0 ? a.sink2a : a.sink2b; const float mf = fmaxf(mref, sk), al = __builtin_amdgcn_exp2f(mref - mf);
         const float inv = al / (ltot * al + __builtin_amdgcn_exp2f(sk - mf));
         bf16_t* op = a.O + (size_t)qrow * 1024 + a.ocol0 + wg * 64 + 4 * hi;
 #pragma unroll
@@ -449,7 +484,6 @@
     } else {
         const float inv = 1.0f / ltot;
         float* X = (float*)lds;
-        __syncthreads();
         if (wg == 1) {
 #pragma unroll
             for (int i = 0; i < NDB; ++i)
@@ -523,6 +557,68 @@
     }
 }
 
+
+#define XB_TMO      128
+#define XB_XCNT(j)  (256  + 64 * (j))
+#define XB_XSUB(j)  (1280 + 64 * (j))
+#define XB_XGEN(j)  (2304 + 64 * (j))
+#define XB_TOP      3328
+#define XB_TOPGEN   3392
+#define XCD_BAR_WORDS 3456
+#define XB_SPIN_CAP (1u << 22)
+__device__ __forceinline__ unsigned xb_ld(unsigned* p)              { return __hip_atomic_load(p, __ATOMIC_RELAXED, __HIP_MEMORY_SCOPE_AGENT); }
+__device__ __forceinline__ unsigned xb_add(unsigned* p, unsigned v) { return __hip_atomic_fetch_add(p, v, __ATOMIC_RELAXED, __HIP_MEMORY_SCOPE_AGENT); }
+__device__ __forceinline__ unsigned xb_xcc_id() { return (unsigned)__builtin_amdgcn_s_getreg((3 << 11) | 20) & 0xFu; }
+#define XB_SPIN(cond, bar) do { unsigned _sp = 0; while (cond) { __builtin_amdgcn_s_sleep(1); \
+    if ((++_sp & 255u) == 0u) { if (xb_ld(&(bar)[XB_TMO])) break; if (_sp > XB_SPIN_CAP) { atomicAdd(&(bar)[XB_TMO], 1u); break; } } } } while (0)
+struct XcdBarrier { unsigned* bar; unsigned x; volatile LAS unsigned* st; };
+__device__ __forceinline__ XcdBarrier xcd_barrier_post(unsigned* bar, volatile LAS unsigned* st) {
+    XcdBarrier b; b.bar = bar; b.x = xb_xcc_id(); b.st = st;
+    if (threadIdx.x == 0) (void)xb_add(&bar[XB_XCNT(b.x)], 1u);
+    return b;
+}
+__device__ __forceinline__ void xcd_barrier_complete(unsigned* bar, unsigned x, unsigned& nloc, unsigned& nx) {
+    const unsigned G = gridDim.x * gridDim.y * gridDim.z;
+    unsigned sum, cnt, mine, sp = 0u;
+    for (;;) {
+        sum = 0u; cnt = 0u; mine = 0u;
+#pragma unroll
+        for (unsigned j = 0; j < 16; ++j) { const unsigned c = xb_ld(&bar[XB_XCNT(j)]); sum += c; cnt += (c > 0u) ? 1u : 0u; mine = (j == x) ? c : mine; }
+        if (sum == G) break;
+        __builtin_amdgcn_s_sleep(1);
+        if ((++sp & 255u) == 0u) { if (xb_ld(&bar[XB_TMO])) break; if (sp > XB_SPIN_CAP) { atomicAdd(&bar[XB_TMO], 1u); break; } }
+    }
+    nloc = mine > 0u ? mine : 1u; nx = cnt > 0u ? cnt : 1u;
+}
+__device__ __forceinline__ void xcd_barrier(const XcdBarrier& b) {
+    asm volatile("s_waitcnt vmcnt(0)" ::: "memory");
+    __syncthreads();
+    if (threadIdx.x == 0) {
+        unsigned* bar = b.bar;
+        __builtin_amdgcn_s_waitcnt(0);
+        unsigned nloc = b.st[0], nx = b.st[1];
+        if (nloc == 0u) { xcd_barrier_complete(bar, b.x, nloc, nx); b.st[0] = nloc; b.st[1] = nx; }
+        const unsigned old = xb_add(&bar[XB_XSUB(b.x)], 1u);
+        const unsigned gen = old / nloc;
+        if (old + 1u == (gen + 1u) * nloc) {
+            __builtin_amdgcn_fence(__ATOMIC_RELEASE, "agent");
+            asm volatile("s_waitcnt vmcnt(0)" ::: "memory");
+            const unsigned og = xb_add(&bar[XB_TOP], 1u);
+            const unsigned tg = og / nx;
+            if (og + 1u == (tg + 1u) * nx) xb_add(&bar[XB_TOPGEN], 1u);
+            else XB_SPIN(xb_ld(&bar[XB_TOPGEN]) == tg, bar);
+            __builtin_amdgcn_fence(__ATOMIC_ACQUIRE, "agent");
+            xb_add(&bar[XB_XGEN(b.x)], 1u);
+            asm volatile("s_waitcnt vmcnt(0)" ::: "memory");
+        } else {
+            XB_SPIN(xb_ld(&bar[XB_XGEN(b.x)]) == gen, bar);
+            __builtin_amdgcn_fence(__ATOMIC_ACQUIRE, "agent");
+            asm volatile("s_waitcnt vmcnt(0)" ::: "memory");
+        }
+    }
+    __syncthreads();
+}
+
 #ifndef PHASES
 #define PHASES 0xFFFFFF
 #endif
@@ -536,9 +632,13 @@
     const int G = gridDim.x, bx = blockIdx.x;
     const int vcu = (G % 8 == 0) ? (bx % 8) * (G / 8) + bx / 8 : bx;
     const int gw = vcu * 8 + wave, ngw = G * 8;
+    __builtin_assume(gw >= 0 && gw < 8192 && ngw >= 8 && ngw <= 8192 && G >= 1 && G <= 1024);
     const __attribute__((address_space(4))) Args* ap = (const __attribute__((address_space(4))) Args*)__builtin_amdgcn_kernarg_segment_ptr();
     asm volatile("" : "+s"(ap));
-    unsigned char* ws = ap->ws;
+    unsigned long long wsi = (unsigned long long)ap->ws, outi = (unsigned long long)ap->out;
+#define ws ((unsigned char*)(GAS unsigned char*)wsi)
+#define out ((float*)(GAS float*)outi)
+#define INP(i) ((const float*)(const GAS float*)(ap->in[i]))
     LAS unsigned char* lds3 = (LAS unsigned char*)lds;
 #define mod ((float*)(ws + WS_MOD))
 #define Hh ((bf16_t*)(ws + WS_H))
@@ -546,17 +646,20 @@
 #define VTB ((bf16_t*)(ws + WS_VT))
 #define Gh ((float*)(ws + WS_HALO))
 #define RT ((const f32x2*)(ws + WS_ROPE))
-#define OPQ() asm volatile("" : "+s"(ws), "+s"(out), "+s"(ap))
-    float* out = ap->out;
+#define OPQ() asm volatile("" : "+s"(wsi), "+s"(outi), "+s"(ap))
+    if (tid < 16) ((LAS unsigned*)(lds3 + LDS_BYTES - 64))[tid] = 0u;
+    __syncthreads();
+    XcdBarrier xbar = xcd_barrier_post((unsigned*)ws, (volatile LAS unsigned*)(lds3 + LDS_BYTES - 64));
+#define GSYNC() do { xcd_barrier(xbar); OPQ(); } while (0)
 
     if (EN(0)) {
         float* cact = (float*)lds;
-        for (int idx = tid; idx < NSEQ * 1024; idx += 512) { const int b = idx >> 10, k = idx & 1023; const float cv = b < 2 ? ap->in[2][b * 1024 + k] : ap->in[3][(b - 2) * 1024 + k];
+        for (int idx = tid; idx < NSEQ * 1024; idx += 512) { const int b = idx >> 10, k = idx & 1023; const float cv = b < 2 ? INP(2)[b * 1024 + k] : INP(3)[(b - 2) * 1024 + k];
             cact[idx] = cv * __builtin_amdgcn_rcpf(1.0f + __expf(-cv)); }
         __syncthreads();
         for (int item = bx + G * wave; item < 384; item += G * 8) {
             const int li = item / 96, n = (item % 96) * 64 + lane;
-            const float* wp = ap->in[4] + (size_t)li * 1024 * 6144 + n;
+            const float* wp = INP(4) + (size_t)li * 1024 * 6144 + n;
             float acc[NSEQ];
 #pragma unroll
             for (int b = 0; b < NSEQ; ++b) acc[b] = 0.f;
@@ -565,7 +668,7 @@
 #pragma unroll
                 for (int b = 0; b < NSEQ; ++b) { const f32x4 cv = *(const f32x4*)(cact + b * 1024 + 4 * k4); acc[b] += (cv[0] * w0 + cv[1] * w1) + (cv[2] * w2 + cv[3] * w3); }
             }
-            const float bias = ap->in[5][li * 6144 + n];
+            const float bias = INP(5)[li * 6144 + n];
 #pragma unroll
             for (int b = 0; b < NSEQ; ++b) mod[(size_t)(li * NSEQ + b) * 6144 + n] = acc[b] + bias;
         }
@@ -573,14 +676,14 @@
         float* scr = (float*)(lds + wave * 16384);
         for (int mi = 0; mi < 18; ++mi) {
             const float* W; int K, N, mode = 0; bf16_t* WT;
-            if (mi < 2) { W = ap->in[8] + (size_t)mi * 1024 * 1024; K = 1024; N = 1024; WT = (bf16_t*)(ws + WS_FNET) + (size_t)mi * 1024 * 1024; }
-            else if (mi == 2) { W = ap->in[10]; K = 1024; N = 1536; WT = (bf16_t*)(ws + WS_SWAQKV); }
-            else if (mi == 3) { W = ap->in[14]; K = 1024; N = 1024; WT = (bf16_t*)(ws + WS_SWAWO); }
-            else if (mi == 4) { W = ap->in[15]; K = 1024; N = 3072; WT = (bf16_t*)(ws + WS_DIFFQKV); }
-            else if (mi == 5) { W = ap->in[23]; K = 1024; N = 1024; WT = (bf16_t*)(ws + WS_DIFFWO); }
-            else if (mi < 10) { const int l = mi - 6; W = ap->in[24] + (size_t)l * 1024 * FF; K = 1024; N = FF; WT = (bf16_t*)(ws + WS_GU + l * GU_STRIDE); mode = 1; }
-            else if (mi < 14) { const int l = mi - 10; W = ap->in[25] + (size_t)l * 1024 * FF; K = 1024; N = FF; WT = (bf16_t*)(ws + WS_GU + l * GU_STRIDE); mode = 2; }
-            else { const int l = mi - 14; W = ap->in[28] + (size_t)l * FF * 1024; K = FF; N = 1024; WT = (bf16_t*)(ws + WS_DOWN + l * DOWN_STRIDE); }
+            if (mi < 2) { W = INP(8) + (size_t)mi * 1024 * 1024; K = 1024; N = 1024; WT = (bf16_t*)(ws + WS_FNET) + (size_t)mi * 1024 * 1024; }
+            else if (mi == 2) { W = INP(10); K = 1024; N = 1536; WT = (bf16_t*)(ws + WS_SWAQKV); }
+            else if (mi == 3) { W = INP(14); K = 1024; N = 1024; WT = (bf16_t*)(ws + WS_SWAWO); }
+            else if (mi == 4) { W = INP(15); K = 1024; N = 3072; WT = (bf16_t*)(ws + WS_DIFFQKV); }
+            else if (mi == 5) { W = INP(23); K = 1024; N = 1024; WT = (bf16_t*)(ws + WS_DIFFWO); }
+            else if (mi < 10) { const int l = mi - 6; W = INP(24) + (size_t)l * 1024 * FF; K = 1024; N = FF; WT = (bf16_t*)(ws + WS_GU + l * GU_STRIDE); mode = 1; }
+            else if (mi < 14) { const int l = mi - 10; W = INP(25) + (size_t)l * 1024 * FF; K = 1024; N = FF; WT = (bf16_t*)(ws + WS_GU + l * GU_STRIDE); mode = 2; }
+            else { const int l = mi - 14; W = INP(28) + (size_t)l * FF * 1024; K = FF; N = 1024; WT = (bf16_t*)(ws + WS_DOWN + l * DOWN_STRIDE); }
             const int nitems = (K / 64) * (N / 32);
             for (int it = gw; it < nitems; it += ngw) transpose_item(W, K, N, WT, mode, scr, it, lane);
         }
@@ -605,15 +708,15 @@
     for (int layer = 0; layer < 4; ++layer) {
         const int kind = layer % 3, jm = layer / 3;
         const float* modl = mod + (size_t)layer * NSEQ * 6144;
-        const float* xs0 = layer == 0 ? ap->in[0] : out; const float* xs1 = layer == 0 ? ap->in[1] : out + (size_t)TP * 1024;
-        if (EN(1)) prep_phase(xs0, xs1, ap->in[6] + layer * 1024, modl, 0, 1, Hh, gw, ngw, lane);
-        grid.sync(); OPQ();
+        const float* xs0 = layer == 0 ? INP(0) : out; const float* xs1 = layer == 0 ? INP(1) : out + (size_t)TP * 1024;
+        if (EN(1)) prep_phase(xs0, xs1, INP(6) + layer * 1024, modl, 0, 1, Hh, gw, ngw, lane);
+        GSYNC();
         const char* wo_w; const float* wo_b = nullptr;
         if (kind == 0) {
             for (int part = 0; part < 2; ++part) { ProbF0 p{256, (const char*)(ws + WS_DC), (const char*)Hh, BIG, part, G, bx}; if (EN(2)) pg8::gemm_phase(lds3, p); }
-            grid.sync(); OPQ();
+            GSYNC();
             { ProbF1 p{256, (const char*)(ws + WS_D1), BIG, (const f32x2*)(ws + WS_TWP), (const f32x2*)(ws + WS_TWS), G, bx}; if (EN(3)) pg8::gemm_phase(lds3, p); }
-            grid.sync(); OPQ();
+            GSYNC();
             { ProbF2p p{256, (const char*)(ws + WS_D2), (const char*)BIG, Hh, G, bx}; if (EN(4)) pg8::gemm_phase(lds3, p); }
             if (EN(5)) {
                 constexpr float C16[16] = {1.f, 0.9238795325112867f, 0.7071067811865476f, 0.3826834323650898f, 0.f, -0.3826834323650898f, -0.7071067811865476f, -0.9238795325112867f,
@@ -637,13 +740,13 @@
                         dst[(size_t)(128 * k2) * 1024] = f2bf(acc * 0.25f); }
                 }
             }
-            grid.sync(); OPQ();
-            wo_w = (const char*)(ws + WS_FNET + (size_t)jm * 1024 * 1024 * 2); wo_b = ap->in[9] + jm * 1024;
+            GSYNC();
+            wo_w = (const char*)(ws + WS_FNET + (size_t)jm * 1024 * 1024 * 2); wo_b = INP(9) + jm * 1024;
         } else if (kind == 1) {
             { ProbQKV p{1024, (const char*)Hh, (const char*)(ws + WS_SWAQKV), 5, 1, BIG, 1280, VTB, G, bx}; if (EN(6)) pg8::gemm_phase(lds3, p); }
-            grid.sync(); OPQ();
-            if (EN(7)) qkpost_phase(BIG, 1280, 16, 4, ap->in[11], ap->in[12], RT, gw, ngw, lane);
-            grid.sync(); OPQ();
+            GSYNC();
+            if (EN(7)) qkpost_phase(BIG, 1280, 16, 4, INP(11), INP(12), RT, gw, ngw, lane);
+            GSYNC();
             {
                 AttnArgs a; a.QK = BIG; a.ldq = 1280; a.VT = VTB; a.O = Hh; a.lam = 0.f; a.post = 0.f; a.subg = nullptr;
                 for (int ph = 0; ph < 2; ++ph) {
@@ -656,23 +759,23 @@
                         a.qcol0 = hd0 * 64; a.kcol = 1024 + kvh * 64; a.vrow0 = kvh * 64; a.ocol0 = hd0 * 64;
                         const int lo = a.qpos0 - 128 < 0 ? 0 : a.qpos0 - 128, hi_ = a.qpos0 + 256 > a.S ? a.S : a.qpos0 + 256;
                         a.kt_lo = lo >> 6; a.kt_hi = hi_ >> 6;
-                        a.sink2a = ap->in[13][hd0] * LOG2E; a.sink2b = ap->in[13][hd0 + 1] * LOG2E;
+                        a.sink2a = INP(13)[hd0] * LOG2E; a.sink2b = INP(13)[hd0 + 1] * LOG2E;
                         if (EN(8)) attn_unit<0>(lds, a);
                     }
                 }
             }
-            grid.sync(); OPQ();
+            GSYNC();
             wo_w = (const char*)(ws + WS_SWAWO);
         } else {
             { ProbQKV p{1024, (const char*)Hh, (const char*)(ws + WS_DIFFQKV), 8, 4, BIG, 2048, VTB, G, bx}; if (EN(6)) pg8::gemm_phase(lds3, p); }
-            grid.sync(); OPQ();
-            if (EN(7)) qkpost_phase(BIG, 2048, 16, 16, ap->in[16], ap->in[17], RT, gw, ngw, lane);
-            grid.sync(); OPQ();
+            GSYNC();
+            if (EN(7)) qkpost_phase(BIG, 2048, 16, 16, INP(16), INP(17), RT, gw, ngw, lane);
+            GSYNC();
             {
                 float d1 = 0.f, d2 = 0.f;
-                for (int i = 0; i < 64; ++i) { d1 += ap->in[18][i] * ap->in[19][i]; d2 += ap->in[20][i] * ap->in[21][i]; }
+                for (int i = 0; i < 64; ++i) { d1 += INP(18)[i] * INP(19)[i]; d2 += INP(20)[i] * INP(21)[i]; }
                 const float lambda_init = 0.8f - 0.6f * 0.5488116360940264f;
-                AttnArgs a; a.QK = BIG; a.ldq = 2048; a.VT = VTB; a.O = Hh; a.lam = __expf(d1) - __expf(d2) + lambda_init; a.post = 1.0f - lambda_init; a.subg = ap->in[22];
+                AttnArgs a; a.QK = BIG; a.ldq = 2048; a.VT = VTB; a.O = Hh; a.lam = __expf(d1) - __expf(d2) + lambda_init; a.post = 1.0f - lambda_init; a.subg = INP(22);
                 a.sink2a = 0.f; a.sink2b = 0.f;
                 for (int ph = 0; ph < 2; ++ph) {
                     const int NU = ph == 0 ? 2048 : 4096, nqb = ph == 0 ? 128 : 16;
@@ -686,23 +789,34 @@
                     }
                 }
             }
-            grid.sync(); OPQ();
+            GSYNC();
             wo_w = (const char*)(ws + WS_DIFFWO);
         }
         { ProbResid p{1024, (const char*)Hh, 2048u, wo_w, xs0, xs1, out, modl + 2 * 1024, wo_b, G, bx}; if (EN(10)) pg8::gemm_phase(lds3, p); }
-        grid.sync(); OPQ();
-        if (EN(1)) prep_phase(out, out + (size_t)TP * 1024, ap->in[7] + layer * 1024, modl, 3, 4, Hh, gw, ngw, lane);
-        grid.sync(); OPQ();
+        GSYNC();
+        if (EN(1)) prep_phase(out, out + (size_t)TP * 1024, INP(7) + layer * 1024, modl, 3, 4, Hh, gw, ngw, lane);
+        GSYNC();
         const char* gu = (const char*)(ws + WS_GU + layer * GU_STRIDE);
         { ProbHalo p{1024, (const char*)Hh, gu, Gh, G, bx}; if (EN(11)) pg8::gemm_phase(lds3, p); }
-        grid.sync(); OPQ();
-        { ProbGateUp p{1024, (const char*)Hh, gu, Gh, ap->in[26] + (size_t)layer * 3 * FF, ap->in[27] + (size_t)layer * FF, BIG, G, bx}; if (EN(12)) pg8::gemm_phase(lds3, p); }
-        grid.sync(); OPQ();
+        GSYNC();
+        { ProbGateUp p{1024, (const char*)Hh, gu, Gh, INP(26) + (size_t)layer * 3 * FF, INP(27) + (size_t)layer * FF, BIG, G, bx}; if (EN(12)) pg8::gemm_phase(lds3, p); }
+        GSYNC();
         { ProbResid p{FF, (const char*)BIG, (unsigned)(FF * 2), (const char*)(ws + WS_DOWN + layer * DOWN_STRIDE), out, out + (size_t)TP * 1024, out, modl + 5 * 1024, nullptr, G, bx}; if (EN(13)) pg8::gemm_phase(lds3, p); }
-        if (layer < 3) { grid.sync(); OPQ(); }
-    }
-}
-
+        if (layer < 3) GSYNC();
+    }
+}
+
+#undef ws
+#undef out
+#undef INP
+#undef OPQ
+#undef GSYNC
+#undef mod
+#undef Hh
+#undef BIG
+#undef VTB
+#undef Gh
+#undef RT
 extern "C" void kernel_launch(void* const* d_in, const int* in_sizes, int n_in, void* d_out, int out_size, void* d_ws, size_t ws_size, hipStream_t stream) {
     static int grid = 0;
     if (grid == 0) {
@@ -715,6 +829,7 @@
         grid = cus * 1;
     }
     if (grid < 0) return;
+    (void)hipMemsetAsync(d_ws, 0, 16384, stream);
     Args a{};
     for (int i = 0; i < 29; ++i) a.in[i] = (const float*)d_in[i];
     a.out = (float*)d_out; a.ws = (unsigned char*)d_ws;
```
